# Kernel tuning notes

Measured on AMD Instinct MI355X. Metric: run time of the kernel, lower is better.

The kernel has to match this reference:

```python
"""Two layers of a bidirectional hybrid encoder trunk (Hymba-style parallel head groups).

Each layer:  x += 0.5 * SwiGLU(RMSNorm(x))                      (macaron half-step 1)
             h  = RMSNorm(x); p = h @ W_in  (one combined projection, columns split over groups)
             groups: A 2-D neighbourhood attention | B multi-head latent attention |
                     C differential attention (+ shared T5 bias) | D GQA with 2-D axial rotary
             x += concat(A, B, C, D) @ W_out
             x += 0.5 * SwiGLU(RMSNorm(x))                      (macaron half-step 2)
             x  = RMSNorm(x)                                    (Conformer block-final norm)
Input x: (BATCH, SEQ, D_MODEL) float32.  Output: (BATCH, SEQ, D_MODEL).
Token t sits on a grid at row t // GRID_W, column t % GRID_W.
"""
import math
import jax, jax.numpy as jnp
from jax import lax


D_MODEL = 1024
BATCH = 2
SEQ = 8192
DEPTH = 2

GRID_W = 64
EPS = 1e-6
Q_BLOCK = 128
ROPE_THETA = 10000.0
NEG_INF = -1e30

N_GROUPS = 4
GROUP_WIDTH = D_MODEL // N_GROUPS
MIX_WIDTH = N_GROUPS * GROUP_WIDTH
D_FF = 256 * ((8 * D_MODEL // 3 + 255) // 256)

NA_HEAD_DIM = 64
NA_HEADS = GROUP_WIDTH // NA_HEAD_DIM
NA_KH = 8
NA_KW = 16
MLA_HEADS = 4
MLA_V = GROUP_WIDTH // MLA_HEADS
MLA_NOPE = 64
MLA_ROPE = 32
MLA_Q_RANK = D_MODEL // 4
MLA_KV_RANK = D_MODEL // 8
DIFF_HEADS = 4
DIFF_V = GROUP_WIDTH // DIFF_HEADS
DIFF_QK = DIFF_V // 2
GQA_HEADS = 4
GQA_KV_HEADS = 2
GQA_DIM = GROUP_WIDTH // GQA_HEADS
T5_BUCKETS = 32
T5_MAX_DIST = 128

A_IN = 3 * NA_HEADS * NA_HEAD_DIM
B_IN = MLA_Q_RANK + MLA_KV_RANK + MLA_ROPE
C_IN = 3 * DIFF_HEADS * DIFF_V
D_IN = (GQA_HEADS + 2 * GQA_KV_HEADS) * GQA_DIM
IN_WIDTH = A_IN + B_IN + C_IN + D_IN
IN_SPLITS = [A_IN, A_IN + B_IN, A_IN + B_IN + C_IN]


def rms_norm(x, g):
    xf = x.astype(jnp.float32)
    y = xf * lax.rsqrt(jnp.mean(xf * xf, axis=-1, keepdims=True) + EPS)
    return (y * g.astype(jnp.float32)).astype(x.dtype)


def swiglu(h, w_gate, w_up, w_down):
    return (jax.nn.silu(h @ w_gate) * (h @ w_up)) @ w_down


def rope_angles(pos, dim):
    inv = jnp.exp(-math.log(ROPE_THETA) * jnp.arange(0, dim, 2, dtype=jnp.float32) / dim)
    return pos.astype(jnp.float32)[:, None] * inv[None, :]


def apply_rope(x, ang):
    half = x.shape[-1] // 2
    xf = x.astype(jnp.float32)
    x1, x2 = xf[..., :half], xf[..., half:]
    cos, sin = jnp.cos(ang), jnp.sin(ang)
    return jnp.concatenate([x1 * cos - x2 * sin, x1 * sin + x2 * cos], axis=-1).astype(x.dtype)


def axial_rope(x, ang_row, ang_col):
    half = x.shape[-1] // 2
    return jnp.concatenate([apply_rope(x[..., :half], ang_row), apply_rope(x[..., half:], ang_col)], axis=-1)


def t5_bucket(rel):
    half = T5_BUCKETS // 2
    max_exact = half // 2
    n = jnp.abs(rel)
    large = max_exact + (jnp.log(jnp.maximum(n, 1).astype(jnp.float32) / max_exact)
                         / math.log(T5_MAX_DIST / max_exact) * (half - max_exact)).astype(jnp.int32)
    large = jnp.minimum(large, half - 1)
    return jnp.where(rel > 0, half, 0) + jnp.where(n < max_exact, n, large)


def sweep_query_blocks(block_fn, *q_arrays):
    b, s = q_arrays[0].shape[:2]
    nb = s // Q_BLOCK
    blocks = tuple(jnp.swapaxes(a.reshape((b, nb, Q_BLOCK) + a.shape[2:]), 0, 1) for a in q_arrays)
    out = lax.map(lambda a: block_fn(*a), (jnp.arange(nb, dtype=jnp.int32),) + blocks)
    out = jnp.swapaxes(out, 0, 1)
    return out.reshape((b, s) + out.shape[3:])


def neighbourhood_attention(q, k, v, rpb):
    b, s, h, d = q.shape
    rows = s // GRID_W
    kh = min(NA_KH, rows)
    n_cb = GRID_W // NA_KW
    kb = 2 * NA_KW
    r = jnp.arange(rows)
    row_idx = jnp.clip(r - kh // 2, 0, rows - kh)[:, None] + jnp.arange(kh)[None, :]
    cb_start = jnp.clip(jnp.arange(n_cb) * NA_KW - NA_KW // 2, 0, GRID_W - kb)
    col_idx = cb_start[:, None] + jnp.arange(kb)[None, :]
    q_col = jnp.arange(GRID_W).reshape(n_cb, NA_KW)
    q_start = jnp.clip(q_col - NA_KW // 2, 0, GRID_W - NA_KW)
    kc = col_idx[:, None, :]
    valid = (kc >= q_start[..., None]) & (kc < q_start[..., None] + NA_KW)
    dr = row_idx - r[:, None] + NA_KH - 1
    dc = jnp.clip(kc - q_col[..., None] + NA_KW - 1, 0, 2 * NA_KW - 2)
    bias = rpb[:, dr[:, :, None, None, None], dc[None, None]]
    bias = jnp.transpose(bias, (1, 3, 4, 0, 2, 5)).astype(jnp.float32)
    qg = q.reshape(b, rows, n_cb, NA_KW, h, d)
    kg = k.reshape(b, rows, GRID_W, h, d)[:, row_idx][:, :, :, col_idx]
    vg = v.reshape(b, rows, GRID_W, h, d)[:, row_idx][:, :, :, col_idx]
    logits = jnp.einsum('brcqhd,brkcjhd->brcqhkj', qg, kg,
                        preferred_element_type=jnp.float32) * (d ** -0.5) + bias
    logits = jnp.where(valid[:, :, None, None, :], logits, NEG_INF)
    p = jax.nn.softmax(logits.reshape(logits.shape[:-2] + (kh * kb,)), axis=-1)
    p = p.reshape(logits.shape).astype(v.dtype)
    out = jnp.einsum('brcqhkj,brkcjhd->brcqhd', p, vg)
    return out.reshape(b, s, h, d)


def dense_attention(q, k, v):
    scale = q.shape[-1] ** -0.5

    def block(i, qb):
        logits = jnp.einsum('bqhd,bkhd->bhqk', qb, k, preferred_element_type=jnp.float32) * scale
        p = jax.nn.softmax(logits, axis=-1).astype(v.dtype)
        return jnp.einsum('bhqk,bkhd->bqhd', p, v)

    return sweep_query_blocks(block, q)


def gqa_attention(q, k, v):
    b, s, hq, d = q.shape
    hkv = k.shape[2]
    qg = q.reshape(b, s, hkv, hq // hkv, d)
    scale = d ** -0.5

    def block(i, qb):
        logits = jnp.einsum('bqngd,bknd->bngqk', qb, k, preferred_element_type=jnp.float32) * scale
        p = jax.nn.softmax(logits, axis=-1).astype(v.dtype)
        return jnp.einsum('bngqk,bknd->bqngd', p, v)

    return sweep_query_blocks(block, qg).reshape(b, s, hq, d)


def diff_attention(q, k, v, lam, t5_table):
    s = q.shape[1]
    scale = q.shape[-1] ** -0.5
    kpos = jnp.arange(s, dtype=jnp.int32)

    def block(i, qb):
        qpos = i * Q_BLOCK + jnp.arange(Q_BLOCK, dtype=jnp.int32)
        bias = t5_table[t5_bucket(kpos[None, :] - qpos[:, None])]
        bias = jnp.transpose(bias, (2, 0, 1)).astype(jnp.float32)
        logits = jnp.einsum('bqhmd,bkhmd->bhmqk', qb, k,
                            preferred_element_type=jnp.float32) * scale + bias[None, :, None]
        p = jax.nn.softmax(logits, axis=-1)
        w = (p[:, :, 0] - lam * p[:, :, 1]).astype(v.dtype)
        return jnp.einsum('bhqk,bkhd->bqhd', w, v)

    return sweep_query_blocks(block, q)


def neighbourhood_mixer(p, q_norm, k_norm, rpb, beta):
    b, s, _ = p.shape
    p = p.reshape(b, s, 3, NA_HEADS, NA_HEAD_DIM)
    q = rms_norm(p[:, :, 0], q_norm)
    k = rms_norm(p[:, :, 1], k_norm)
    y = neighbourhood_attention(q, k, p[:, :, 2], rpb)
    return rms_norm(y.reshape(b, s, GROUP_WIDTH), beta)


def mla_mixer(p, q_lat_norm, w_uq, kv_lat_norm, w_ukv, q_norm, k_norm, beta, ang):
    b, s, _ = p.shape
    c_q, c_kv, k_rope = jnp.split(p, [MLA_Q_RANK, MLA_Q_RANK + MLA_KV_RANK], axis=-1)
    q = (rms_norm(c_q, q_lat_norm) @ w_uq).reshape(b, s, MLA_HEADS, MLA_NOPE + MLA_ROPE)
    kv = (rms_norm(c_kv, kv_lat_norm) @ w_ukv).reshape(b, s, MLA_HEADS, MLA_NOPE + MLA_V)
    k_nope, v = kv[..., :MLA_NOPE], kv[..., MLA_NOPE:]
    k_rope = jnp.broadcast_to(k_rope[:, :, None, :], (b, s, MLA_HEADS, MLA_ROPE))
    k = jnp.concatenate([k_nope, k_rope], axis=-1)
    q = rms_norm(q, q_norm)
    k = rms_norm(k, k_norm)
    q = jnp.concatenate([q[..., :MLA_NOPE], apply_rope(q[..., MLA_NOPE:], ang)], axis=-1)
    k = jnp.concatenate([k[..., :MLA_NOPE], apply_rope(k[..., MLA_NOPE:], ang)], axis=-1)
    y = dense_attention(q, k, v)
    return rms_norm(y.reshape(b, s, GROUP_WIDTH), beta)


def diff_mixer(p, q_norm, k_norm, lam_params, subln, t5_table, lambda_init):
    b, s, _ = p.shape
    pq, pk, pv = jnp.split(p, 3, axis=-1)
    q = rms_norm(pq.reshape(b, s, DIFF_HEADS, 2, DIFF_QK), q_norm)
    k = rms_norm(pk.reshape(b, s, DIFF_HEADS, 2, DIFF_QK), k_norm)
    v = pv.reshape(b, s, DIFF_HEADS, DIFF_V)
    lp = lam_params.astype(jnp.float32)
    lam = jnp.exp(jnp.sum(lp[0] * lp[1])) - jnp.exp(jnp.sum(lp[2] * lp[3])) + lambda_init
    y = diff_attention(q, k, v, lam, t5_table)
    y = rms_norm(y, subln) * (1.0 - lambda_init)
    return y.reshape(b, s, GROUP_WIDTH)


def gqa_mixer(p, q_norm, k_norm, beta, ang_row, ang_col):
    b, s, _ = p.shape
    nq = GQA_HEADS * GQA_DIM
    nk = GQA_KV_HEADS * GQA_DIM
    pq, pk, pv = jnp.split(p, [nq, nq + nk], axis=-1)
    q = rms_norm(pq.reshape(b, s, GQA_HEADS, GQA_DIM), q_norm)
    k = rms_norm(pk.reshape(b, s, GQA_KV_HEADS, GQA_DIM), k_norm)
    v = pv.reshape(b, s, GQA_KV_HEADS, GQA_DIM)
    q = axial_rope(q, ang_row, ang_col)
    k = axial_rope(k, ang_row, ang_col)
    y = gqa_attention(q, k, v)
    return rms_norm(y.reshape(b, s, GROUP_WIDTH), beta)


def diff_lambda_init(layer):
    return 0.8 - 0.6 * math.exp(-0.3 * layer)


def setup_inputs(seed: int = 0) -> dict:
    key = jax.random.key(seed)
    ks = iter(jax.random.split(key, 64))
    L = DEPTH

    def nrm(shape, scale):
        return scale * jax.random.normal(next(ks), shape, jnp.float32)

    def gain(shape):
        return 1.0 + nrm(shape, 0.05)

    return {
        'x': nrm((BATCH, SEQ, D_MODEL), 1.0),
        'ffn1_norm': gain((L, D_MODEL)),
        'ffn1_w_gate': nrm((L, D_MODEL, D_FF), D_MODEL ** -0.5),
        'ffn1_w_up': nrm((L, D_MODEL, D_FF), D_MODEL ** -0.5),
        'ffn1_w_down': nrm((L, D_FF, D_MODEL), D_FF ** -0.5),
        'mix_norm': gain((L, D_MODEL)),
        'w_in': nrm((L, D_MODEL, IN_WIDTH), D_MODEL ** -0.5),
        'na_q_norm': gain((L, NA_HEAD_DIM)),
        'na_k_norm': gain((L, NA_HEAD_DIM)),
        'na_rpb': nrm((L, NA_HEADS, 2 * NA_KH - 1, 2 * NA_KW - 1), 0.1),
        'na_beta': gain((L, GROUP_WIDTH)),
        'mla_q_lat_norm': gain((L, MLA_Q_RANK)),
        'mla_w_uq': nrm((L, MLA_Q_RANK, MLA_HEADS * (MLA_NOPE + MLA_ROPE)), MLA_Q_RANK ** -0.5),
        'mla_kv_lat_norm': gain((L, MLA_KV_RANK)),
        'mla_w_ukv': nrm((L, MLA_KV_RANK, MLA_HEADS * (MLA_NOPE + MLA_V)), MLA_KV_RANK ** -0.5),
        'mla_q_norm': gain((L, MLA_NOPE + MLA_ROPE)),
        'mla_k_norm': gain((L, MLA_NOPE + MLA_ROPE)),
        'mla_beta': gain((L, GROUP_WIDTH)),
        'diff_q_norm': gain((L, DIFF_QK)),
        'diff_k_norm': gain((L, DIFF_QK)),
        'diff_lambda': nrm((L, 4, DIFF_QK), 0.1),
        'diff_subln': gain((L, DIFF_V)),
        'gqa_q_norm': gain((L, GQA_DIM)),
        'gqa_k_norm': gain((L, GQA_DIM)),
        'gqa_beta': gain((L, GROUP_WIDTH)),
        'w_out': nrm((L, MIX_WIDTH, D_MODEL), MIX_WIDTH ** -0.5),
        'ffn2_norm': gain((L, D_MODEL)),
        'ffn2_w_gate': nrm((L, D_MODEL, D_FF), D_MODEL ** -0.5),
        'ffn2_w_up': nrm((L, D_MODEL, D_FF), D_MODEL ** -0.5),
        'ffn2_w_down': nrm((L, D_FF, D_MODEL), D_FF ** -0.5),
        'final_norm': gain((L, D_MODEL)),
        't5_bias': nrm((T5_BUCKETS, DIFF_HEADS), 0.1),
    }


def reference(x, ffn1_norm, ffn1_w_gate, ffn1_w_up, ffn1_w_down, mix_norm, w_in,
              na_q_norm, na_k_norm, na_rpb, na_beta,
              mla_q_lat_norm, mla_w_uq, mla_kv_lat_norm, mla_w_ukv, mla_q_norm, mla_k_norm, mla_beta,
              diff_q_norm, diff_k_norm, diff_lambda, diff_subln,
              gqa_q_norm, gqa_k_norm, gqa_beta, w_out,
              ffn2_norm, ffn2_w_gate, ffn2_w_up, ffn2_w_down, final_norm, t5_bias):
    s = x.shape[1]
    t = jnp.arange(s, dtype=jnp.int32)
    ang_seq = rope_angles(t, MLA_ROPE)[None, :, None, :]
    ang_row = rope_angles(t // GRID_W, GQA_DIM // 2)[None, :, None, :]
    ang_col = rope_angles(t % GRID_W, GQA_DIM // 2)[None, :, None, :]
    for l in range(DEPTH):
        x = x + 0.5 * swiglu(rms_norm(x, ffn1_norm[l]), ffn1_w_gate[l], ffn1_w_up[l], ffn1_w_down[l])
        h = rms_norm(x, mix_norm[l])
        pa, pb, pc, pd = jnp.split(h @ w_in[l], IN_SPLITS, axis=-1)
        ya = neighbourhood_mixer(pa, na_q_norm[l], na_k_norm[l], na_rpb[l], na_beta[l])
        yb = mla_mixer(pb, mla_q_lat_norm[l], mla_w_uq[l], mla_kv_lat_norm[l], mla_w_ukv[l],
                       mla_q_norm[l], mla_k_norm[l], mla_beta[l], ang_seq)
        yc = diff_mixer(pc, diff_q_norm[l], diff_k_norm[l], diff_lambda[l], diff_subln[l],
                        t5_bias, diff_lambda_init(l))
        yd = gqa_mixer(pd, gqa_q_norm[l], gqa_k_norm[l], gqa_beta[l], ang_row, ang_col)
        x = x + jnp.concatenate([ya, yb, yc, yd], axis=-1) @ w_out[l]
        x = x + 0.5 * swiglu(rms_norm(x, ffn2_norm[l]), ffn2_w_gate[l], ffn2_w_up[l], ffn2_w_down[l])
        x = rms_norm(x, final_norm[l])
    return x
```

## Files before the change

### kernel.hip

```cpp
#include <hip/hip_runtime.h>
#include <hip/hip_cooperative_groups.h>
#include <cstdio>
#include <cstdint>
namespace cg = cooperative_groups;

#ifndef MK_ENABLE
#define MK_ENABLE 0xFFFFFF
#endif
#define EN(k) ((MK_ENABLE >> (k)) & 1)
#ifndef MK_DUP
#define MK_DUP -1
#endif
#ifndef MK_SPLIT
#define MK_SPLIT 0
#endif

#define LAS __attribute__((address_space(3)))
typedef unsigned short bf16_t;
typedef short bf16x8 __attribute__((ext_vector_type(8)));
typedef float f32x4 __attribute__((ext_vector_type(4)));
typedef float f32x16 __attribute__((ext_vector_type(16)));
typedef unsigned u32x4 __attribute__((ext_vector_type(4)));
typedef unsigned u32x2 __attribute__((ext_vector_type(2)));
typedef float f32x2_t __attribute__((ext_vector_type(2)));
typedef __bf16 bf16x2_t __attribute__((ext_vector_type(2)));

constexpr int BATCH = 2, SEQ = 8192, DM = 1024, MROWS = BATCH * SEQ, DFF = 2816, NIN = 2560, NTILE = SEQ / 64, DEPTH = 2;
constexpr float EPS = 1e-6f;
constexpr float LOG2E = 1.4426950408889634f;
constexpr int NWAVES = 8, NTHREADS = 512;

constexpr size_t MiB = 1u << 20;
constexpr size_t WS_SS0 = 65536;
constexpr size_t WS_SSP = 252 * MiB;
constexpr size_t WS_TAB = 1 * MiB;
constexpr size_t WS_WGU1 = 3 * MiB, WS_WD1 = 14 * MiB, WS_WIN = 19 * MiB + 512 * 1024, WS_WOUT = 24 * MiB + 512 * 1024, WS_WGU2 = 26 * MiB + 512 * 1024, WS_WD2 = 37 * MiB + 512 * 1024;
constexpr size_t WS_WUQ = 43 * MiB, WS_WUKV = 43 * MiB + 256 * 1024;
constexpr size_t WS_XB = 44 * MiB;
constexpr size_t WS_R = 76 * MiB;
constexpr size_t WS_QA = 156 * MiB, WS_KA = 164 * MiB, WS_VA = 172 * MiB, WS_QB = 180 * MiB, WS_KB = 192 * MiB, WS_VB = 204 * MiB;
constexpr size_t WS_QC = 212 * MiB, WS_KC = 220 * MiB, WS_VC = 228 * MiB, WS_QD = 236 * MiB, WS_KD = 244 * MiB, WS_VD = 248 * MiB, WS_END = 256 * MiB;
constexpr int LDS_BYTES = 147456;
constexpr int LDS_MISC = LDS_BYTES - 64;
constexpr size_t WS_BAR = 0, BAR_ZERO_BYTES = 16384;

__device__ __forceinline__ unsigned pk2(float lo, float hi) { f32x2_t v = {lo, hi}; bf16x2_t b = __builtin_convertvector(v, bf16x2_t); return __builtin_bit_cast(unsigned, b); }
__device__ __forceinline__ float bf2f(unsigned short u) { return __uint_as_float(((unsigned)u) << 16); }
__device__ __forceinline__ void unpack8(const u32x4 u, float* v) {
    v[0] = __uint_as_float(u.x << 16); v[1] = __uint_as_float(u.x & 0xffff0000u); v[2] = __uint_as_float(u.y << 16); v[3] = __uint_as_float(u.y & 0xffff0000u);
    v[4] = __uint_as_float(u.z << 16); v[5] = __uint_as_float(u.z & 0xffff0000u); v[6] = __uint_as_float(u.w << 16); v[7] = __uint_as_float(u.w & 0xffff0000u);
}
__device__ __forceinline__ u32x4 pack8(const float* v) { u32x4 u; u.x = pk2(v[0], v[1]); u.y = pk2(v[2], v[3]); u.z = pk2(v[4], v[5]); u.w = pk2(v[6], v[7]); return u; }
__device__ __forceinline__ float wave_sum(float v) {
#pragma unroll
    for (int o = 1; o < 64; o <<= 1) v += __shfl_xor(v, o);
    return v;
}

namespace pg8 {
constexpr int BM = 256, BK = 64, HALF = 128, HTB = HALF * BK * 2, STAGE_BYTES = 8 * HTB, NXCD = 8, WGM = 8;
__host__ __device__ __forceinline__ int lds_byte(int r, int c) { const int st = (r >> 4) * 2 + (c >> 5), rr = r & 15, cc = c & 31, ob = rr * 64 + cc * 2; return st * 1024 + (ob ^ (((ob >> 9) & 1) << 5)); }
__host__ __device__ __forceinline__ void stage_rc(int b, int& R, int& C) { const int st = b / 1024, sb = b % 1024, swz = sb ^ (((sb >> 9) & 1) << 5); R = (st >> 1) * 16 + swz / 64; C = (st & 1) * 32 + (swz % 64) / 2; }
__host__ __device__ __forceinline__ int perm32(int rho) { const int n = rho >> 4, i = rho & 15; return 8 * (i >> 2) + 4 * n + (i & 3); }
struct Unit { int pm, pn; };
struct Gemm { const bf16_t* A; const bf16_t* Bt; int M, N, K; };
struct StaticOrder {
    int nM, nN, nwg, G, c;
    __host__ __device__ void init(int M, int N, int G_, int c_) { nM = M / BM; nN = N / BM; nwg = nM * nN; G = G_; c = c_; }
    __host__ __device__ bool next(int i, Unit& u) const {
        const long L = (long)i * G + c; if (L >= nwg) return false;
        int wgid = (int)L; { const int q = nwg / NXCD, r = nwg % NXCD, xcd = wgid % NXCD, off = wgid / NXCD; wgid = (xcd < r ? xcd * (q + 1) : r * (q + 1) + (xcd - r) * q) + off; }
        const int nig = WGM * nN, gid = wgid / nig, fm = gid * WGM, gsz = (nM - fm) < WGM ? (nM - fm) : WGM;
        u.pm = fm + ((wgid % nig) % gsz); u.pn = (wgid % nig) / gsz; return true;
    }
    __device__ __forceinline__ void a_ready(const Unit&) const {}
    __device__ __forceinline__ void done(const Unit&) const {}
};

__device__ __forceinline__ float sum16(const float* p) {
    const f32x4 a = *(const f32x4*)p, b = *(const f32x4*)(p + 4), c = *(const f32x4*)(p + 8), d = *(const f32x4*)(p + 12);
    return (((a[0] + a[1]) + (a[2] + a[3])) + ((b[0] + b[1]) + (b[2] + b[3]))) + (((c[0] + c[1]) + (c[2] + c[3])) + ((d[0] + d[1]) + (d[2] + d[3])));
}
struct RowScale {
    const float* ss1; const float* ssp; const float* ssgp;
    __device__ __forceinline__ float get(int row) const {
        const float s = ss1 ? ss1[row] : sum16(ssp + (size_t)row * 16);
        float rs = 1.0f / sqrtf(s * (1.0f / DM) + EPS);
        if (ssgp) { const float rsn = 1.0f / sqrtf(rs * rs * sum16(ssgp + (size_t)row * 16) * (1.0f / DM) + EPS); rs *= rsn; }
        return rs;
    }
};

struct EpiSwiGLU {
    static constexpr bool PERM = true, AFTER_DRAIN = false;
    bf16_t* O; RowScale rsc;
    __device__ __forceinline__ void operator()(const f32x4 (&acc)[2][2][4][2], const Unit& u, int wr, int wc, int fr, int fq) const {
        const int row0 = u.pm * BM + wr * 64 + fr, col0 = u.pn * HALF + wc * 32 + 8 * fq;
#pragma unroll
        for (int ai = 0; ai < 2; ++ai)
#pragma unroll
            for (int m = 0; m < 4; ++m) {
                const int row = row0 + ai * HALF + m * 16; const float rs = rsc.get(row);
                float a[8];
#pragma unroll
                for (int n = 0; n < 2; ++n)
#pragma unroll
                    for (int i = 0; i < 4; ++i) {
                        const float g = acc[ai][0][m][n][i] * rs, up = acc[ai][1][m][n][i] * rs;
                        const float sg = g * __builtin_amdgcn_rcpf(1.0f + __builtin_amdgcn_exp2f(-g * LOG2E));
                        a[n * 4 + i] = sg * up;
                    }
                *(u32x4*)(O + (size_t)row * DFF + col0) = pack8(a);
            }
    }
};
struct EpiScaleBf16 {
    static constexpr bool PERM = true, AFTER_DRAIN = false;
    bf16_t* O; int ldo; RowScale rsc;
    __device__ __forceinline__ void operator()(const f32x4 (&acc)[2][2][4][2], const Unit& u, int wr, int wc, int fr, int fq) const {
        const int row0 = u.pm * BM + wr * 64 + fr, col0 = u.pn * BM + wc * 32 + 8 * fq;
#pragma unroll
        for (int ai = 0; ai < 2; ++ai)
#pragma unroll
            for (int m = 0; m < 4; ++m) {
                const int row = row0 + ai * HALF + m * 16; const float rs = rsc.get(row);
#pragma unroll
                for (int bj = 0; bj < 2; ++bj) {
                    float a[8];
#pragma unroll
                    for (int n = 0; n < 2; ++n)
#pragma unroll
                        for (int i = 0; i < 4; ++i) a[n * 4 + i] = acc[ai][bj][m][n][i] * rs;
                    *(u32x4*)(O + (size_t)row * ldo + col0 + bj * HALF) = pack8(a);
                }
            }
    }
};
struct EpiResid {
    static constexpr bool PERM = false, AFTER_DRAIN = false;
    const float* base; const float* bss; const float* bg; float alpha; float* out; bf16_t* outb; float* ss_out; const float* gf; float* ssg_out;
    __device__ __forceinline__ void operator()(const f32x4 (&acc)[2][2][4][2], const Unit& u, int wr, int wc, int fr, int fq) const {
        const int row0 = u.pm * BM + wr * 64 + fr, col0 = u.pn * BM + wc * 32 + 4 * fq;
#pragma unroll
        for (int ai = 0; ai < 2; ++ai)
#pragma unroll
            for (int m = 0; m < 4; ++m) {
                const int row = row0 + ai * HALF + m * 16; const size_t off = (size_t)row * DM + col0;
                float brs = 1.0f; if (bss) brs = 1.0f / sqrtf(sum16(bss + (size_t)row * 16) * (1.0f / DM) + EPS);
                float s = 0.f, sg = 0.f;
#pragma unroll
                for (int bj = 0; bj < 2; ++bj)
#pragma unroll
                    for (int n = 0; n < 2; ++n) {
                        const int co = bj * HALF + n * 16;
                        f32x4 b = *(const f32x4*)(base + off + co);
                        if (bss) { const f32x4 g = *(const f32x4*)(bg + col0 + co); b = b * g * brs; }
                        const f32x4 v = b + acc[ai][bj][m][n] * alpha;
                        *(f32x4*)(out + off + co) = v;
                        u32x2 w; w.x = pk2(v[0], v[1]); w.y = pk2(v[2], v[3]); *(u32x2*)(outb + off + co) = w;
                        s += (v[0] * v[0] + v[1] * v[1]) + (v[2] * v[2] + v[3] * v[3]);
                        if (gf) { const f32x4 g2 = *(const f32x4*)(gf + col0 + co); const f32x4 t = v * g2; sg += (t[0] * t[0] + t[1] * t[1]) + (t[2] * t[2] + t[3] * t[3]); }
                    }
                s += __shfl_xor(s, 16); s += __shfl_xor(s, 32);
                if (fq == 0) ss_out[(size_t)row * 16 + u.pn * 4 + wc] = s;
                if (gf) { sg += __shfl_xor(sg, 16); sg += __shfl_xor(sg, 32); if (fq == 0) ssg_out[(size_t)row * 16 + u.pn * 4 + wc] = sg; }
            }
    }
};

template <class Epi, class Sched, bool ALIGN_EPI = false, bool SP2 = false>
__device__ __forceinline__ void gemm_phase(LAS unsigned char* lds, const Gemm g, const Sched& S, const Epi& E, const int tid) {
    const int wid = __builtin_amdgcn_readfirstlane(tid >> 6), lane = tid & 63, wr = wid >> 2, wc = wid & 3, fr = lane & 15, fq = lane >> 4;
    const int K = g.K, nt = K / BK;
    unsigned voffA[2], voffB[2];
#pragma unroll
    for (int i = 0; i < 2; ++i) { int R, C; stage_rc(tid * 16 + i * 8192, R, C); const int Rb = Epi::PERM ? ((R & ~31) + perm32(R & 31)) : R;
        voffA[i] = (unsigned)(R * K + C) * 2u; voffB[i] = (unsigned)(Rb * K + C) * 2u; }
    const size_t kstep = (size_t)(BK * 2);
    const size_t hstep = (size_t)HALF * K * 2;
    const size_t tstep = 2 * hstep;
    const unsigned ldsw = (unsigned)wid * 1024u;
    const int aoff = lds_byte(wr * 64 + fr, fq * 8), boff = lds_byte(wc * 32 + fr, fq * 8);
#define PG8_SA(b, h) (((b) * 2 + (h)) * HTB)
#define PG8_SB(b, h) ((4 + (b) * 2 + (h)) * HTB)
#define PG8_STAGE(bufoff, gbase, voff) do { _Pragma("unroll") for (int _i = 0; _i < 2; ++_i) \
        __builtin_amdgcn_global_load_lds((const unsigned*)((const char*)(gbase) + (voff)[_i]), (LAS unsigned*)(lds + (bufoff) + ldsw + _i * 8192), 16, 0, 0); } while (0)
#define PG8_LDA(dst, b, h) do { _Pragma("unroll") for (int m = 0; m < 4; ++m) _Pragma("unroll") for (int k = 0; k < 2; ++k) dst[m][k] = *(const LAS bf16x8*)(lds + PG8_SA(b, h) + aoff + m * 2048 + k * 1024); } while (0)
#define PG8_LDB(dst, b, h) do { _Pragma("unroll") for (int n = 0; n < 2; ++n) _Pragma("unroll") for (int k = 0; k < 2; ++k) dst[n][k] = *(const LAS bf16x8*)(lds + PG8_SB(b, h) + boff + n * 2048 + k * 1024); } while (0)
#define PG8_MMA(ai, bj, At, Bt) do { __builtin_amdgcn_s_setprio(1); _Pragma("unroll") for (int m = 0; m < 4; ++m) _Pragma("unroll") for (int n = 0; n < 2; ++n) _Pragma("unroll") for (int k = 0; k < 2; ++k) \
        acc[ai][bj][m][n] = __builtin_amdgcn_mfma_f32_16x16x32_bf16(Bt[n][k], At[m][k], acc[ai][bj][m][n], 0, 0, 0); __builtin_amdgcn_s_setprio(0); } while (0)
#define PG8_WAIT_V(n) asm volatile("s_waitcnt vmcnt(" #n ")" ::: "memory")
#define PG8_WAIT_L(n) asm volatile("s_waitcnt lgkmcnt(" #n ")" ::: "memory")
#define PG8_BAR __builtin_amdgcn_s_barrier()
#define PG8_SCHED __builtin_amdgcn_sched_barrier(0)
    Unit cur, nxt; int ui = 0;
    if (!S.next(0, cur)) return;
    f32x4 acc[2][2][4][2];
#pragma unroll
    for (int a = 0; a < 2; ++a)
#pragma unroll
        for (int b = 0; b < 2; ++b)
#pragma unroll
            for (int m = 0; m < 4; ++m)
#pragma unroll
                for (int n = 0; n < 2; ++n) acc[a][b][m][n] = (f32x4){0.f, 0.f, 0.f, 0.f};
    bf16x8 At[4][2], B0[2][2], B1[2][2];
    const char* cA = (const char*)g.A + (size_t)cur.pm * tstep; const char* cB = (const char*)g.Bt + (size_t)cur.pn * tstep;
    S.a_ready(cur);
    if constexpr (SP2) {
        PG8_STAGE(PG8_SB(0, 0), cB, voffB); PG8_STAGE(PG8_SB(0, 1), cB + hstep, voffB); PG8_STAGE(PG8_SA(0, 0), cA, voffA); PG8_STAGE(PG8_SA(0, 1), cA + hstep, voffA);
        if (wr == 1) PG8_BAR;
        PG8_WAIT_V(2); PG8_BAR;
        PG8_STAGE(PG8_SB(1, 0), cB + kstep, voffB); PG8_STAGE(PG8_SA(1, 0), cA + kstep, voffA); PG8_STAGE(PG8_SB(1, 1), cB + hstep + kstep, voffB);
        PG8_WAIT_V(6); PG8_BAR;
    } else {
        PG8_STAGE(PG8_SB(0, 0), cB, voffB); PG8_STAGE(PG8_SA(0, 0), cA, voffA); PG8_STAGE(PG8_SB(0, 1), cB + hstep, voffB); PG8_STAGE(PG8_SA(0, 1), cA + hstep, voffA);
        if (wr == 1) PG8_BAR;
        PG8_WAIT_V(4); PG8_BAR;
        PG8_STAGE(PG8_SB(1, 0), cB + kstep, voffB); PG8_STAGE(PG8_SA(1, 0), cA + kstep, voffA); PG8_STAGE(PG8_SB(1, 1), cB + hstep + kstep, voffB);
        PG8_WAIT_V(6); PG8_BAR;
    }
    for (;;) {
        const bool has_next = S.next(ui + 1, nxt);
        const char* nA = has_next ? (const char*)g.A + (size_t)nxt.pm * tstep : cA; const char* nB = has_next ? (const char*)g.Bt + (size_t)nxt.pn * tstep : cB;
        for (int t = 0; t < nt; t += 2) {
            const bool last = (t == nt - 2);
            const char* a1 = cA + (size_t)(t + 1) * kstep;
            const char* a2 = last ? nA : cA + (size_t)(t + 2) * kstep; const char* b2 = last ? nB : cB + (size_t)(t + 2) * kstep;
            const char* a3 = a2 + kstep; const char* b3 = b2 + kstep;
            if (last && has_next) S.a_ready(nxt);
            if constexpr (SP2) {
            PG8_LDB(B0, 0, 0); PG8_LDB(B1, 0, 1); PG8_SCHED; PG8_LDA(At, 0, 0); PG8_STAGE(PG8_SA(1, 1), a1 + hstep, voffA);
            PG8_WAIT_V(8); PG8_WAIT_L(0); PG8_BAR; PG8_MMA(0, 0, At, B0); PG8_MMA(0, 1, At, B1); PG8_BAR; PG8_SCHED;
            PG8_LDA(At, 0, 1); PG8_STAGE(PG8_SB(0, 0), b2, voffB); PG8_STAGE(PG8_SB(0, 1), b2 + hstep, voffB); PG8_STAGE(PG8_SA(0, 0), a2, voffA);
            PG8_WAIT_V(8); PG8_WAIT_L(0); PG8_BAR; PG8_MMA(1, 0, At, B0); PG8_MMA(1, 1, At, B1); PG8_BAR; PG8_SCHED;
            PG8_LDB(B0, 1, 0); PG8_LDB(B1, 1, 1); PG8_SCHED; PG8_LDA(At, 1, 0); PG8_STAGE(PG8_SA(0, 1), a2 + hstep, voffA);
            PG8_WAIT_V(8); PG8_WAIT_L(0); PG8_BAR; PG8_MMA(0, 0, At, B0); PG8_MMA(0, 1, At, B1); PG8_BAR; PG8_SCHED;
            PG8_LDA(At, 1, 1); PG8_STAGE(PG8_SB(1, 0), b3, voffB); PG8_STAGE(PG8_SB(1, 1), b3 + hstep, voffB); PG8_STAGE(PG8_SA(1, 0), a3, voffA);
            PG8_WAIT_V(8); PG8_WAIT_L(0); PG8_BAR; PG8_MMA(1, 0, At, B0); PG8_MMA(1, 1, At, B1); PG8_BAR; PG8_SCHED;
            } else {
            PG8_LDB(B0, 0, 0); PG8_SCHED; PG8_LDA(At, 0, 0); PG8_STAGE(PG8_SA(1, 1), a1 + hstep, voffA);
            PG8_WAIT_L(8); PG8_BAR; PG8_WAIT_L(0); PG8_MMA(0, 0, At, B0); PG8_BAR; PG8_SCHED;
            PG8_LDB(B1, 0, 1); PG8_STAGE(PG8_SB(0, 0), b2, voffB);
            PG8_BAR; PG8_WAIT_L(0); PG8_MMA(0, 1, At, B1); PG8_BAR;
            PG8_LDA(At, 0, 1); PG8_STAGE(PG8_SA(0, 0), a2, voffA);
            PG8_BAR; PG8_WAIT_L(0); PG8_MMA(1, 0, At, B0); PG8_BAR; PG8_SCHED;
            PG8_STAGE(PG8_SB(0, 1), b2 + hstep, voffB);
            PG8_WAIT_V(6); PG8_BAR; PG8_MMA(1, 1, At, B1); PG8_BAR;
            PG8_LDB(B0, 1, 0); PG8_SCHED; PG8_LDA(At, 1, 0); PG8_STAGE(PG8_SA(0, 1), a2 + hstep, voffA);
            PG8_WAIT_L(8); PG8_BAR; PG8_WAIT_L(0); PG8_MMA(0, 0, At, B0); PG8_BAR; PG8_SCHED;
            PG8_LDB(B1, 1, 1); PG8_STAGE(PG8_SB(1, 0), b3, voffB);
            PG8_BAR; PG8_WAIT_L(0); PG8_MMA(0, 1, At, B1); PG8_BAR;
            PG8_LDA(At, 1, 1); PG8_STAGE(PG8_SA(1, 0), a3, voffA);
            PG8_BAR; PG8_WAIT_L(0); PG8_MMA(1, 0, At, B0); PG8_BAR; PG8_SCHED;
            PG8_STAGE(PG8_SB(1, 1), b3 + hstep, voffB);
            PG8_WAIT_V(6); PG8_BAR; PG8_MMA(1, 1, At, B1); PG8_BAR;
            }
        }
        if constexpr (ALIGN_EPI) { if (wr == 0) PG8_BAR; }
        if constexpr (!Epi::AFTER_DRAIN) { E(acc, cur, wr, wc, fr, fq); S.done(cur); }
        if (!has_next) break;
#pragma unroll
        for (int a = 0; a < 2; ++a)
#pragma unroll
            for (int b = 0; b < 2; ++b)
#pragma unroll
                for (int m = 0; m < 4; ++m)
#pragma unroll
                    for (int n = 0; n < 2; ++n) acc[a][b][m][n] = (f32x4){0.f, 0.f, 0.f, 0.f};
        cur = nxt; cA = nA; cB = nB; ++ui;
        if constexpr (ALIGN_EPI) { if (wr == 1) PG8_BAR; }
    }
    PG8_WAIT_V(0);
    if constexpr (!ALIGN_EPI) { if (wr == 0) PG8_BAR; }
    PG8_BAR;
#undef PG8_SA
#undef PG8_SB
#undef PG8_STAGE
#undef PG8_LDA
#undef PG8_LDB
#undef PG8_MMA
#undef PG8_WAIT_V
#undef PG8_WAIT_L
#undef PG8_BAR
#undef PG8_SCHED
}
}

#define RLX_AGENT __ATOMIC_RELAXED, __HIP_MEMORY_SCOPE_AGENT
#define XB_TMO      128
#define XB_XCNT(j)  (256  + 64 * (j))
#define XB_XSUB(j)  (1280 + 64 * (j))
#define XB_XGEN(j)  (2304 + 64 * (j))
#define XB_TOP      3328
#define XB_TOPGEN   3392
#define XCD_BAR_WORDS 3456
#define XB_SPIN_CAP (1u << 20)

__device__ __forceinline__ unsigned xb_ld(unsigned* p)              { return __hip_atomic_load(p, __ATOMIC_RELAXED, __HIP_MEMORY_SCOPE_AGENT); }
__device__ __forceinline__ unsigned xb_add(unsigned* p, unsigned v) { return __hip_atomic_fetch_add(p, v, __ATOMIC_RELAXED, __HIP_MEMORY_SCOPE_AGENT); }
__device__ __forceinline__ unsigned xb_xcc_id() { return (unsigned)__builtin_amdgcn_s_getreg((3 << 11) | 20) & 0xFu; }
#define XB_SPIN(cond, bar) do { unsigned _sp = 0; while (cond) { __builtin_amdgcn_s_sleep(1); \
    if ((++_sp & 255u) == 0u) { if (xb_ld(&(bar)[XB_TMO])) break; if (_sp > XB_SPIN_CAP) { atomicAdd(&(bar)[XB_TMO], 1u); break; } } } } while (0)

struct XcdBarrier {
    unsigned* bar; unsigned x;
    volatile LAS unsigned* st;
};

__device__ __forceinline__ XcdBarrier xcd_barrier_post(unsigned* bar, volatile LAS unsigned* st) {
    XcdBarrier b; b.bar = bar; b.x = xb_xcc_id(); b.st = st;
    if (threadIdx.x == 0) (void)xb_add(&bar[XB_XCNT(b.x)], 1u);
    return b;
}
__device__ __forceinline__ void xcd_barrier_complete(unsigned* bar, unsigned x, unsigned& nloc, unsigned& nx) {
    const unsigned G = gridDim.x * gridDim.y * gridDim.z;
    unsigned sum, cnt, mine, sp = 0u;
    for (;;) {
        sum = 0u; cnt = 0u; mine = 0u;
#pragma unroll
        for (unsigned j = 0; j < 16; ++j) { const unsigned c = xb_ld(&bar[XB_XCNT(j)]); sum += c; cnt += (c > 0u) ? 1u : 0u; mine = (j == x) ? c : mine; }
        if (sum == G) break;
        __builtin_amdgcn_s_sleep(1);
        if ((++sp & 255u) == 0u) { if (xb_ld(&bar[XB_TMO])) break; if (sp > XB_SPIN_CAP) { atomicAdd(&bar[XB_TMO], 1u); break; } }
    }
    nloc = mine > 0u ? mine : 1u; nx = cnt > 0u ? cnt : 1u;
}

__device__ __forceinline__ void xcd_barrier(const XcdBarrier& b) {
    asm volatile("s_waitcnt vmcnt(0)" ::: "memory");
    __syncthreads();
    if (threadIdx.x == 0) {
        unsigned* bar = b.bar;
        __builtin_amdgcn_s_waitcnt(0);
        unsigned nloc = b.st[0], nx = b.st[1];
        if (nloc == 0u) { xcd_barrier_complete(bar, b.x, nloc, nx); b.st[0] = nloc; b.st[1] = nx; }
        const unsigned old = xb_add(&bar[XB_XSUB(b.x)], 1u);
        const unsigned gen = old / nloc;
        if (old + 1u == (gen + 1u) * nloc) {
            __builtin_amdgcn_fence(__ATOMIC_RELEASE, "agent");
            asm volatile("s_waitcnt vmcnt(0)" ::: "memory");
            const unsigned og = xb_add(&bar[XB_TOP], 1u);
            const unsigned tg = og / nx;
            if (og + 1u == (tg + 1u) * nx) xb_add(&bar[XB_TOPGEN], 1u);
            else XB_SPIN(xb_ld(&bar[XB_TOPGEN]) == tg, bar);
            __builtin_amdgcn_fence(__ATOMIC_ACQUIRE, "agent");
            xb_add(&bar[XB_XGEN(b.x)], 1u);
            asm volatile("s_waitcnt vmcnt(0)" ::: "memory");
        } else {
            XB_SPIN(xb_ld(&bar[XB_XGEN(b.x)]) == gen, bar);
            __builtin_amdgcn_fence(__ATOMIC_ACQUIRE, "agent");
            asm volatile("s_waitcnt vmcnt(0)" ::: "memory");
        }
    }
    __syncthreads();
}


struct Params { const float* in[32]; float* out; unsigned char* ws; int ph_lo, ph_hi; };
enum { I_X = 0, I_F1N, I_F1G, I_F1U, I_F1D, I_MIXN, I_WIN, I_NAQN, I_NAKN, I_NARPB, I_NABETA, I_MLAQLN, I_MLAWUQ, I_MLAKVLN, I_MLAWUKV, I_MLAQN, I_MLAKN, I_MLABETA,
       I_DQN, I_DKN, I_DLAM, I_DSUBLN, I_GQN, I_GKN, I_GBETA, I_WOUT, I_F2N, I_F2G, I_F2U, I_F2D, I_FINN, I_T5 };
__host__ __device__ __forceinline__ float lambda_init(int l) { return l == 0 ? 0.2f : 0.35550906f; }

typedef const __attribute__((address_space(4))) Params* KParams;
typedef const float* const __attribute__((address_space(4)))* InPtr;
struct Ctx {
    KParams kp; LAS unsigned char* lds; int tid, lane, wave, G, bid;
    __device__ __forceinline__ float* ssp(int k) const { return (float*)(kp->ws + WS_SSP + (size_t)k * MiB); }
    __device__ __forceinline__ float* ss0() const { return (float*)(kp->ws + WS_SS0); }
    __device__ __forceinline__ bf16_t* wsb(size_t off) const { return (bf16_t*)(kp->ws + off); }
};

__device__ __forceinline__ float gain_for(const Ctx& c, int job, int l, int k) {
    InPtr in = c.kp->in;
    switch (job) {
        case 0: { float g = in[I_F1N][l * DM + k]; if (l > 0) g *= in[I_FINN][(l - 1) * DM + k]; return g; }
        case 2: return in[I_MIXN][l * DM + k];
        case 3: { const int gidx = k >> 8, kk = k & 255;
                  if (gidx == 0) return in[I_NABETA][l * 256 + kk];
                  if (gidx == 1) return in[I_MLABETA][l * 256 + kk];
                  if (gidx == 2) return in[I_DSUBLN][l * 64 + (kk & 63)] * (1.0f - lambda_init(l));
                  return in[I_GBETA][l * 256 + kk]; }
        case 4: return in[I_F2N][l * DM + k];
        case 6: return in[I_MLAQLN][l * 256 + k];
        case 7: return in[I_MLAKVLN][l * 128 + k];
        default: return 1.0f;
    }
}
__device__ __forceinline__ void tr_item64(const Ctx& c, const float* W0, const float* W1, int Nsrc, int sc0, int sc1, bf16_t* WT, int K, int n0, int k0, int job, int l, LAS float* scr) {
    const int lane = c.lane, hh = (lane & 15) >> 3, cc = 4 * (lane & 7);
    const float* W = hh ? W1 : W0; const int sc = hh ? sc1 : sc0;
    f32x4 v[16];
#pragma unroll
    for (int i = 0; i < 16; ++i) { const int kk = 4 * i + (lane >> 4);
        v[i] = (f32x4){0.f, 0.f, 0.f, 0.f}; if (sc >= 0) v[i] = *(const f32x4*)(W + (size_t)(k0 + kk) * Nsrc + sc + cc); }
#pragma unroll
    for (int i = 0; i < 16; ++i) { const int kk = 4 * i + (lane >> 4); LAS float* d = scr + kk * 65 + 4 * (lane & 15);
        d[0] = v[i][0]; d[1] = v[i][1]; d[2] = v[i][2]; d[3] = v[i][3]; }
    asm volatile("s_waitcnt lgkmcnt(0)" ::: "memory");
    const int ch = lane & 7;
    float g[8];
#pragma unroll
    for (int i = 0; i < 8; ++i) g[i] = gain_for(c, job, l, k0 + 8 * ch + i);
#pragma unroll
    for (int j = 0; j < 8; ++j) { const int n = (lane >> 3) + 8 * j; const LAS float* s = scr + (8 * ch) * 65 + n;
        u32x4 o; o.x = pk2(s[0 * 65] * g[0], s[1 * 65] * g[1]); o.y = pk2(s[2 * 65] * g[2], s[3 * 65] * g[3]); o.z = pk2(s[4 * 65] * g[4], s[5 * 65] * g[5]); o.w = pk2(s[6 * 65] * g[6], s[7 * 65] * g[7]);
        *(u32x4*)(WT + (size_t)(n0 + n) * K + k0 + 8 * ch) = o; }
    asm volatile("s_waitcnt lgkmcnt(0)" ::: "memory");
}
__device__ __forceinline__ void wconv_layer(const Ctx& c, int l) {
    LAS float* scr = (LAS float*)(c.lds + c.wave * 16640);
    const int gw = c.bid * NWAVES + c.wave, NGW = c.G * NWAVES;
    constexpr int C0 = 16 * 88, C1 = 44 * 16, C2 = 16 * 40, C3 = 16 * 16, C6 = 4 * 6, C7 = 2 * 8;
    constexpr int NITEMS = 2 * C0 + 2 * C1 + C2 + C3 + C6 + C7;
    InPtr in = c.kp->in;
    for (int it = gw; it < NITEMS; it += NGW) {
        int r = it;
        if (r < C0 || (r >= C0 + C1 + C2 + C3 && r < 2 * C0 + C1 + C2 + C3)) {
            const bool second = r >= C0; if (second) r -= C0 + C1 + C2 + C3;
            const int nblk = 88, kb = r / nblk, nb = r % nblk, pn = nb >> 2, blk = nb & 3;
            const float* Wg = second ? in[I_F2G] : in[I_F1G]; const float* Wu = second ? in[I_F2U] : in[I_F1U];
            const float* W = (blk < 2 ? Wg : Wu) + (size_t)l * DM * DFF; const int sc = 128 * pn + 64 * (blk & 1);
            tr_item64(c, W, W, DFF, sc, sc + 32, c.wsb(second ? WS_WGU2 : WS_WGU1), DM, 64 * nb, 64 * kb, second ? 4 : 0, l, scr);
            continue;
        }
        r -= C0;
        if (r < C1) { const int kb = r / 16, nb = r % 16; const float* W = in[I_F1D] + (size_t)l * DFF * DM; tr_item64(c, W, W, DM, 64 * nb, 64 * nb + 32, c.wsb(WS_WD1), DFF, 64 * nb, 64 * kb, 1, l, scr); continue; }
        r -= C1;
        if (r < C2) { const int kb = r / 40, nb = r % 40, n0 = 64 * nb;
            const float* W = in[I_WIN] + (size_t)l * DM * 2464; int sc[2];
#pragma unroll
            for (int hh = 0; hh < 2; ++hh) { const int n = n0 + 32 * hh; sc[hh] = n < 1184 ? n : (n < 1280 ? -1 : n - 96); }
            tr_item64(c, W, W, 2464, sc[0], sc[1], c.wsb(WS_WIN), DM, n0, 64 * kb, 2, l, scr); continue; }
        r -= C2;
        if (r < C3) { const int kb = r / 16, nb = r % 16; const float* W = in[I_WOUT] + (size_t)l * DM * DM; tr_item64(c, W, W, DM, 64 * nb, 64 * nb + 32, c.wsb(WS_WOUT), DM, 64 * nb, 64 * kb, 3, l, scr); continue; }
        r -= C3; r -= C0;
        if (r < C1) { const int kb = r / 16, nb = r % 16; const float* W = in[I_F2D] + (size_t)l * DFF * DM; tr_item64(c, W, W, DM, 64 * nb, 64 * nb + 32, c.wsb(WS_WD2), DFF, 64 * nb, 64 * kb, 5, l, scr); continue; }
        r -= C1;
        if (r < C6) { const int kb = r / 6, nb = r % 6; const float* W = in[I_MLAWUQ] + (size_t)l * 256 * 384; tr_item64(c, W, W, 384, 64 * nb, 64 * nb + 32, c.wsb(WS_WUQ), 256, 64 * nb, 64 * kb, 6, l, scr); continue; }
        r -= C6;
        { const int kb = r / 8, nb = r % 8; const float* W = in[I_MLAWUKV] + (size_t)l * 128 * 512; tr_item64(c, W, W, 512, 64 * nb, 64 * nb + 32, c.wsb(WS_WUKV), 128, 64 * nb, 64 * kb, 7, l, scr); }
    }
}
__device__ __forceinline__ void prologue(const Ctx& c) {
    const int gt = c.bid * NTHREADS + c.tid, NGT = c.G * NTHREADS;
    for (int i = gt; i < SEQ * 16; i += NGT) {
        const int pos = i >> 4, fi = i & 15;
        const float inv = expf(-9.210340371976184f * (float)(2 * fi) / 32.0f);
        const float ang = (float)pos * inv;
        const double a = (double)ang * 0.15915494309189535;
        const double fr = a - rint(a);
        const float f = (float)fr;
        float2 cs; cs.x = __builtin_amdgcn_cosf(f); cs.y = __builtin_amdgcn_sinf(f);
        ((float2*)(c.kp->ws + WS_TAB))[i] = cs;
    }
    const int gw = c.bid * NWAVES + c.wave, NGW = c.G * NWAVES;
    const float* x = c.kp->in[I_X]; bf16_t* xb = c.wsb(WS_XB); float* ss0 = c.ss0();
    for (int row = gw; row < MROWS; row += NGW) {
        const f32x4* xr = (const f32x4*)(x + (size_t)row * DM) + c.lane; float s = 0.f;
#pragma unroll
        for (int j = 0; j < 4; ++j) { const f32x4 v = xr[64 * j]; s += (v[0] * v[0] + v[1] * v[1]) + (v[2] * v[2] + v[3] * v[3]);
            u32x2 w; w.x = pk2(v[0], v[1]); w.y = pk2(v[2], v[3]); *((u32x2*)(xb + (size_t)row * DM) + c.lane + 64 * j) = w; }
        s = wave_sum(s); if (c.lane == 0) ss0[row] = s;
    }
    wconv_layer(c, 0);
}

constexpr int PL_VS = 0, PL_CQ = 36864, PL_CKV = 70656, PL_KR = 88064, PL_RSQ = 96256, PL_RSKV = 96512;
__device__ __forceinline__ void vt_write(const Ctx& c, int nh, bf16_t* Vbase, int kvh0, int tt) {
    const LAS bf16_t* VS = (const LAS bf16_t*)(c.lds + PL_VS);
    const int kc = c.tid >> 6, d = c.tid & 63;
    for (int h = 0; h < nh; ++h) {
        unsigned short e[8];
#pragma unroll
        for (int j = 0; j < 8; ++j) { const int key = 16 * (kc >> 1) + 8 * (j >> 2) + 4 * (kc & 1) + (j & 3); e[j] = VS[(h * 64 + key) * 72 + d]; }
        u32x4 o; o.x = e[0] | ((unsigned)e[1] << 16); o.y = e[2] | ((unsigned)e[3] << 16); o.z = e[4] | ((unsigned)e[5] << 16); o.w = e[6] | ((unsigned)e[7] << 16);
        *(u32x4*)(Vbase + ((size_t)(kvh0 + h) * NTILE + tt) * 4096 + (kc * 64 + d) * 8) = o;
    }
}
__device__ __forceinline__ void prep_unit(const Ctx& c, int l, int T) {
    InPtr in = c.kp->in;
    const int tid = c.tid, tok = tid >> 3, sub = tid & 7, b = T >> 7, tt = T & 127, t = tt * 64 + tok;
    const bf16_t* prow = c.wsb(WS_R) + (size_t)(T * 64 + tok) * NIN;
    LAS bf16_t* VS = (LAS bf16_t*)(c.lds + PL_VS);
    LAS bf16_t* CQ = (LAS bf16_t*)(c.lds + PL_CQ);
    LAS bf16_t* CKV = (LAS bf16_t*)(c.lds + PL_CKV);
    LAS float* KR = (LAS float*)(c.lds + PL_KR);
    LAS float* RSQ = (LAS float*)(c.lds + PL_RSQ);
    LAS float* RSKV = (LAS float*)(c.lds + PL_RSKV);
    const float2* tab = (const float2*)(c.kp->ws + WS_TAB);
    {
        float ssq = 0.f;
#pragma unroll
        for (int i = 0; i < 4; ++i) { const u32x4 u = *(const u32x4*)(prow + 768 + 64 * i + 8 * sub); float v[8]; unpack8(u, v);
#pragma unroll
            for (int j = 0; j < 8; ++j) ssq += v[j] * v[j];
            *(LAS u32x4*)(CQ + tok * 264 + 64 * i + 8 * sub) = u; }
        ssq += __shfl_xor(ssq, 1); ssq += __shfl_xor(ssq, 2); ssq += __shfl_xor(ssq, 4);
        if (sub == 0) RSQ[tok] = 1.0f / sqrtf(ssq * (1.0f / 256.0f) + EPS);
        float ssk = 0.f;
#pragma unroll
        for (int i = 0; i < 2; ++i) { const u32x4 u = *(const u32x4*)(prow + 1024 + 64 * i + 8 * sub); float v[8]; unpack8(u, v);
#pragma unroll
            for (int j = 0; j < 8; ++j) ssk += v[j] * v[j];
            *(LAS u32x4*)(CKV + tok * 136 + 64 * i + 8 * sub) = u; }
        ssk += __shfl_xor(ssk, 1); ssk += __shfl_xor(ssk, 2); ssk += __shfl_xor(ssk, 4);
        if (sub == 0) RSKV[tok] = 1.0f / sqrtf(ssk * (1.0f / 128.0f) + EPS);
        if (sub < 4) { const u32x4 u = *(const u32x4*)(prow + 1152 + 8 * sub); float v[8]; unpack8(u, v);
#pragma unroll
            for (int j = 0; j < 8; ++j) KR[tok * 32 + 8 * sub + j] = v[j]; }
    }
    {
        const float* qg = in[I_NAQN] + l * 64 + sub * 8; const float* kg = in[I_NAKN] + l * 64 + sub * 8;
        bf16_t* QA = c.wsb(WS_QA); bf16_t* KA = c.wsb(WS_KA);
#pragma unroll
        for (int h = 0; h < 4; ++h) {
            float v[8], o[8]; unpack8(*(const u32x4*)(prow + h * 64 + sub * 8), v);
            float s = 0.f;
#pragma unroll
            for (int j = 0; j < 8; ++j) s += v[j] * v[j];
            s += __shfl_xor(s, 1); s += __shfl_xor(s, 2); s += __shfl_xor(s, 4);
            float rs = (1.0f / sqrtf(s * (1.0f / 64.0f) + EPS)) * (0.125f * LOG2E);
#pragma unroll
            for (int j = 0; j < 8; ++j) o[j] = v[j] * rs * qg[j];
            *(u32x4*)(QA + ((size_t)(b * 4 + h) * SEQ + t) * 64 + sub * 8) = pack8(o);
            unpack8(*(const u32x4*)(prow + 256 + h * 64 + sub * 8), v);
            s = 0.f;
#pragma unroll
            for (int j = 0; j < 8; ++j) s += v[j] * v[j];
            s += __shfl_xor(s, 1); s += __shfl_xor(s, 2); s += __shfl_xor(s, 4);
            rs = 1.0f / sqrtf(s * (1.0f / 64.0f) + EPS);
#pragma unroll
            for (int j = 0; j < 8; ++j) o[j] = v[j] * rs * kg[j];
            *(u32x4*)(KA + ((size_t)(b * 4 + h) * NTILE + tt) * 4096 + (sub * 64 + tok) * 8) = pack8(o);
            *(LAS u32x4*)(VS + (h * 64 + tok) * 72 + sub * 8) = *(const u32x4*)(prow + 512 + h * 64 + sub * 8);
        }
    }
    __syncthreads();
    vt_write(c, 4, c.wsb(WS_VA), b * 4, tt);
    __syncthreads();
    {
        const int lane = c.lane, l15 = lane & 15, fq = lane >> 4;
        const bf16_t* Wuq = c.wsb(WS_WUQ); const bf16_t* Wukv = c.wsb(WS_WUKV);
        for (int it = 0; it < 4; ++it) {
            const int task = c.wave + 8 * it;
            if (task < 16) {
                const int mt = task & 3, h = task >> 2, tokl = 16 * mt + l15, tq = tt * 64 + tokl, bh = b * 4 + h;
                f32x4 acc[6];
#pragma unroll
                for (int nt = 0; nt < 6; ++nt) acc[nt] = (f32x4){0.f, 0.f, 0.f, 0.f};
#pragma unroll
                for (int ks = 0; ks < 8; ++ks) {
                    const bf16x8 bfrag = *(const LAS bf16x8*)(CQ + tokl * 264 + 32 * ks + 8 * fq);
#pragma unroll
                    for (int nt = 0; nt < 6; ++nt) {
                        const bf16x8 afrag = *(const bf16x8*)(Wuq + (size_t)(h * 96 + 16 * nt + l15) * 256 + 32 * ks + 8 * fq);
                        acc[nt] = __builtin_amdgcn_mfma_f32_16x16x32_bf16(afrag, bfrag, acc[nt], 0, 0, 0);
                    }
                }
                const float rsq = RSQ[tokl]; float s = 0.f;
#pragma unroll
                for (int nt = 0; nt < 6; ++nt) { acc[nt] = acc[nt] * rsq; s += (acc[nt][0] * acc[nt][0] + acc[nt][1] * acc[nt][1]) + (acc[nt][2] * acc[nt][2] + acc[nt][3] * acc[nt][3]); }
                s += __shfl_xor(s, 16); s += __shfl_xor(s, 32);
                const float rh = 1.0f / sqrtf(s * (1.0f / 96.0f) + EPS);
                const float* gq = in[I_MLAQN] + l * 96 + 4 * fq;
#pragma unroll
                for (int nt = 0; nt < 6; ++nt) { const f32x4 g = *(const f32x4*)(gq + 16 * nt); acc[nt] = acc[nt] * g * rh; }
#pragma unroll
                for (int r = 0; r < 4; ++r) { const float2 cs = tab[tq * 16 + 4 * fq + r]; const float x1 = acc[4][r], x2 = acc[5][r]; acc[4][r] = x1 * cs.x - x2 * cs.y; acc[5][r] = x1 * cs.y + x2 * cs.x; }
                const float sc = 0.10206207261596577f * LOG2E;
                bf16_t* qo = c.wsb(WS_QB) + ((size_t)bh * SEQ + tq) * 96 + 4 * fq;
#pragma unroll
                for (int nt = 0; nt < 6; ++nt) { u32x2 w; w.x = pk2(acc[nt][0] * sc, acc[nt][1] * sc); w.y = pk2(acc[nt][2] * sc, acc[nt][3] * sc); *(u32x2*)(qo + 16 * nt) = w; }
            } else {
                const int tk = task - 16, mt = tk & 3, h = tk >> 2, tokl = 16 * mt + l15, tq = tt * 64 + tokl, bh = b * 4 + h;
                f32x4 acc[8];
#pragma unroll
                for (int nt = 0; nt < 8; ++nt) acc[nt] = (f32x4){0.f, 0.f, 0.f, 0.f};
#pragma unroll
                for (int ks = 0; ks < 4; ++ks) {
                    const bf16x8 bfrag = *(const LAS bf16x8*)(CKV + tokl * 136 + 32 * ks + 8 * fq);
#pragma unroll
                    for (int nt = 0; nt < 8; ++nt) {
                        const bf16x8 afrag = *(const bf16x8*)(Wukv + (size_t)(h * 128 + 16 * nt + l15) * 128 + 32 * ks + 8 * fq);
                        acc[nt] = __builtin_amdgcn_mfma_f32_16x16x32_bf16(afrag, bfrag, acc[nt], 0, 0, 0);
                    }
                }
                const float rskv = RSKV[tokl];
#pragma unroll
                for (int nt = 0; nt < 8; ++nt) acc[nt] = acc[nt] * rskv;
                f32x4 kr1 = *(const LAS f32x4*)(KR + tokl * 32 + 4 * fq), kr2 = *(const LAS f32x4*)(KR + tokl * 32 + 16 + 4 * fq);
                float s = (kr1[0] * kr1[0] + kr1[1] * kr1[1]) + (kr1[2] * kr1[2] + kr1[3] * kr1[3]) + (kr2[0] * kr2[0] + kr2[1] * kr2[1]) + (kr2[2] * kr2[2] + kr2[3] * kr2[3]);
#pragma unroll
                for (int nt = 0; nt < 4; ++nt) s += (acc[nt][0] * acc[nt][0] + acc[nt][1] * acc[nt][1]) + (acc[nt][2] * acc[nt][2] + acc[nt][3] * acc[nt][3]);
                s += __shfl_xor(s, 16); s += __shfl_xor(s, 32);
                const float rh = 1.0f / sqrtf(s * (1.0f / 96.0f) + EPS);
                const float* gk = in[I_MLAKN] + l * 96 + 4 * fq;
#pragma unroll
                for (int nt = 0; nt < 4; ++nt) { const f32x4 g = *(const f32x4*)(gk + 16 * nt); acc[nt] = acc[nt] * g * rh; }
                kr1 = kr1 * *(const f32x4*)(gk + 64) * rh; kr2 = kr2 * *(const f32x4*)(gk + 80) * rh;
#pragma unroll
                for (int r = 0; r < 4; ++r) { const float2 cs = tab[tq * 16 + 4 * fq + r]; const float x1 = kr1[r], x2 = kr2[r]; kr1[r] = x1 * cs.x - x2 * cs.y; kr2[r] = x1 * cs.y + x2 * cs.x; }
                bf16_t* kt = c.wsb(WS_KB) + ((size_t)bh * NTILE + tt) * 6144 + tokl * 8 + (fq & 1) * 4;
#pragma unroll
                for (int nt = 0; nt < 4; ++nt) { u32x2 w; w.x = pk2(acc[nt][0], acc[nt][1]); w.y = pk2(acc[nt][2], acc[nt][3]); *(u32x2*)(kt + (2 * nt + (fq >> 1)) * 512) = w; }
                { u32x2 w; w.x = pk2(kr1[0], kr1[1]); w.y = pk2(kr1[2], kr1[3]); *(u32x2*)(kt + (8 + (fq >> 1)) * 512) = w;
                  w.x = pk2(kr2[0], kr2[1]); w.y = pk2(kr2[2], kr2[3]); *(u32x2*)(kt + (10 + (fq >> 1)) * 512) = w; }
#pragma unroll
                for (int nt = 4; nt < 8; ++nt) { u32x2 w; w.x = pk2(acc[nt][0], acc[nt][1]); w.y = pk2(acc[nt][2], acc[nt][3]); *(LAS u32x2*)(VS + (h * 64 + tokl) * 72 + 16 * (nt - 4) + 4 * fq) = w; }
            }
        }
    }
    __syncthreads();
    vt_write(c, 4, c.wsb(WS_VB), b * 4, tt);
    __syncthreads();
    {
        const float* qg = in[I_DQN] + l * 32 + (sub & 3) * 8; const float* kg = in[I_DKN] + l * 32 + (sub & 3) * 8;
        bf16_t* QC = c.wsb(WS_QC); bf16_t* KC = c.wsb(WS_KC);
#pragma unroll
        for (int h = 0; h < 4; ++h) {
            float v[8], o[8]; unpack8(*(const u32x4*)(prow + 1280 + h * 64 + sub * 8), v);
            float s = 0.f;
#pragma unroll
            for (int j = 0; j < 8; ++j) s += v[j] * v[j];
            s += __shfl_xor(s, 1); s += __shfl_xor(s, 2);
            float rs = (1.0f / sqrtf(s * (1.0f / 32.0f) + EPS)) * (0.17677669529663687f * LOG2E);
#pragma unroll
            for (int j = 0; j < 8; ++j) o[j] = v[j] * rs * qg[j];
            *(u32x4*)(QC + ((size_t)(b * 4 + h) * SEQ + t) * 64 + sub * 8) = pack8(o);
            unpack8(*(const u32x4*)(prow + 1280 + 256 + h * 64 + sub * 8), v);
            s = 0.f;
#pragma unroll
            for (int j = 0; j < 8; ++j) s += v[j] * v[j];
            s += __shfl_xor(s, 1); s += __shfl_xor(s, 2);
            rs = 1.0f / sqrtf(s * (1.0f / 32.0f) + EPS);
#pragma unroll
            for (int j = 0; j < 8; ++j) o[j] = v[j] * rs * kg[j];
            *(u32x4*)(KC + ((size_t)(b * 4 + h) * NTILE + tt) * 4096 + (sub * 64 + tok) * 8) = pack8(o);
            *(LAS u32x4*)(VS + (h * 64 + tok) * 72 + sub * 8) = *(const u32x4*)(prow + 1280 + 512 + h * 64 + sub * 8);
        }
    }
    __syncthreads();
    vt_write(c, 4, c.wsb(WS_VC), b * 4, tt);
    __syncthreads();
    {
        const float* qg = in[I_GQN] + l * 64 + sub * 8; const float* kg = in[I_GKN] + l * 64 + sub * 8;
        bf16_t* QD = c.wsb(WS_QD); bf16_t* KD = c.wsb(WS_KD);
        const int pos = (sub < 4) ? (t >> 6) : (t & 63); const bool first = (sub & 2) == 0;
        float cs_c[8], cs_s[8];
#pragma unroll
        for (int j = 0; j < 8; ++j) { const float2 cs = tab[pos * 16 + 8 * (sub & 1) + j]; cs_c[j] = cs.x; cs_s[j] = cs.y; }
#pragma unroll
        for (int h = 0; h < 6; ++h) {
            const bool isq = h < 4;
            float v[8], o[8]; unpack8(*(const u32x4*)(prow + 2048 + h * 64 + sub * 8), v);
            float s = 0.f;
#pragma unroll
            for (int j = 0; j < 8; ++j) s += v[j] * v[j];
            s += __shfl_xor(s, 1); s += __shfl_xor(s, 2); s += __shfl_xor(s, 4);
            const float rs = 1.0f / sqrtf(s * (1.0f / 64.0f) + EPS);
            const float* g = isq ? qg : kg;
#pragma unroll
            for (int j = 0; j < 8; ++j) v[j] = v[j] * rs * g[j];
            const float sc = isq ? 0.125f * LOG2E : 1.0f;
#pragma unroll
            for (int j = 0; j < 8; ++j) { const float pv = __shfl_xor(v[j], 2); o[j] = (first ? (v[j] * cs_c[j] - pv * cs_s[j]) : (pv * cs_s[j] + v[j] * cs_c[j])) * sc; }
            if (isq) *(u32x4*)(QD + ((size_t)(b * 4 + h) * SEQ + t) * 64 + sub * 8) = pack8(o);
            else *(u32x4*)(KD + ((size_t)(b * 2 + (h - 4)) * NTILE + tt) * 4096 + (sub * 64 + tok) * 8) = pack8(o);
        }
#pragma unroll
        for (int h = 0; h < 2; ++h) *(LAS u32x4*)(VS + (h * 64 + tok) * 72 + sub * 8) = *(const u32x4*)(prow + 2048 + 384 + h * 64 + sub * 8);
    }
    __syncthreads();
    vt_write(c, 2, c.wsb(WS_VD), b * 2, tt);
    __syncthreads();
}

namespace att {
constexpr int SLOT_K = 12288, SLOT = 20480, LUT_OFF = 69632, PARK_OFF = 73728;
struct Args { const bf16_t* Q; const bf16_t* K; const bf16_t* V; bf16_t* Y; int ycol, kv_shift, nkvh; const float* lut_src; const float* lam_src; float lam_init; };
__device__ __forceinline__ int crow(int r, int hi) { return (r & 3) + 8 * (r >> 2) + 4 * hi; }
__device__ __forceinline__ int iclamp(int v, int lo, int hi) { return v < lo ? lo : (v > hi ? hi : v); }
__device__ __forceinline__ void glds16(const bf16_t* src, LAS unsigned char* dst) { __builtin_amdgcn_global_load_lds((const unsigned*)src, (LAS unsigned*)dst, 16, 0, 0); }

__device__ __forceinline__ float max2f(float a, float b) { return __builtin_amdgcn_fmed3f(a, b, __builtin_inff()); }
template <int MODE, int DQK>
__device__ __forceinline__ void unit(const Args& a, int bh, int qb, LAS unsigned char* lds, const int tid) {
    constexpr int NQF = DQK / 16, NMAP = (MODE == 1) ? 2 : 1, FPM = NQF / NMAP, NKP = DQK / 8, NP = NKP + 8, NPW = (NP + 7) / 8, KT_ELEMS = DQK * 64;
    constexpr float THR = 5.0f;
    const int lane = tid & 63, r32 = lane & 31, hi = lane >> 5, w = __builtin_amdgcn_readfirstlane(tid >> 6);
    const int b = bh >> 2, h = bh & 3, kvh = b * a.nkvh + (h >> a.kv_shift);
    const int qrow = qb * 256 + 32 * w + r32;
    int t_lo = 0, t_hi = NTILE, my_lo = 0, my_hi = NTILE, myr = 0;
    if (MODE == 2) { const int r0 = qb * 4; t_lo = iclamp(r0 - 4, 0, 120); t_hi = iclamp(r0 + 3 - 4, 0, 120) + 8; myr = r0 + (w >> 1); my_lo = iclamp(myr - 4, 0, 120); my_hi = my_lo + 8; }
    const int NT = t_hi - t_lo;
    LAS float* lut = (LAS float*)(lds + LUT_OFF);
    if (MODE == 1) {
        for (int i = tid; i < 257; i += NTHREADS) { const int rel = i - 128, n = rel < 0 ? -rel : rel;
            int large = 8 + (int)(logf((float)(n < 1 ? 1 : n) / 8.0f) / 2.772588722239781f * 8.0f); large = large > 15 ? 15 : large;
            const int bucket = (rel > 0 ? 16 : 0) + (n < 8 ? n : large);
            lut[i] = a.lut_src[bucket * 4 + h] * LOG2E; }
    }
    if (MODE == 2) { for (int i = tid; i < 465; i += NTHREADS) lut[i] = a.lut_src[h * 465 + i] * LOG2E; }
    bf16x8 qf[NQF];
    { const bf16_t* qp = a.Q + ((size_t)bh * SEQ + qrow) * DQK + 8 * hi;
#pragma unroll
      for (int d0 = 0; d0 < NQF; ++d0) qf[d0] = *(const bf16x8*)(qp + 16 * d0); }
    float mrun[NMAP], lrun[NMAP]; f32x16 o[NMAP][2]; f32x16 negm = f32x16{};
#pragma unroll
    for (int mp = 0; mp < NMAP; ++mp) { mrun[mp] = 0.f; lrun[mp] = 0.f; o[mp][0] = f32x16{}; o[mp][1] = f32x16{}; }
    bool started = false;
    const bf16_t* Kt = a.K + (size_t)kvh * NTILE * KT_ELEMS; const bf16_t* Vt = a.V + (size_t)kvh * NTILE * 4096;
#define ATT_ISSUE(t, slot) do { _Pragma("unroll") for (int j_ = 0; j_ < NPW; ++j_) { int p_ = w + 8 * j_; if (p_ >= NP) p_ -= 8; \
        if (p_ < NKP) glds16(Kt + (size_t)(t) * KT_ELEMS + p_ * 512 + lane * 8, lds + (slot) * SLOT + p_ * 1024); \
        else glds16(Vt + (size_t)(t) * 4096 + (p_ - NKP) * 512 + lane * 8, lds + (slot) * SLOT + SLOT_K + (p_ - NKP) * 1024); } } while (0)
    ATT_ISSUE(t_lo, 0);
    if (NT > 1) ATT_ISSUE(t_lo + 1, 1);
    int slot = 0;
    for (int i = 0; i < NT; ++i) {
        if (i + 1 < NT) { if constexpr (NPW == 2) asm volatile("s_waitcnt vmcnt(2)" ::: "memory"); else asm volatile("s_waitcnt vmcnt(3)" ::: "memory"); }
        else asm volatile("s_waitcnt vmcnt(0)" ::: "memory");
        asm volatile("s_waitcnt lgkmcnt(0)" ::: "memory"); __builtin_amdgcn_s_barrier(); asm volatile("" ::: "memory");
        if (i + 2 < NT) { const int s2 = slot >= 1 ? slot - 1 : 2; ATT_ISSUE(t_lo + i + 2, s2); }
        const int t = t_lo + i;
        if (MODE != 2 || (t >= my_lo && t < my_hi)) {
            const LAS unsigned char* ks = lds + slot * SLOT + hi * 1024 + r32 * 16;
            const LAS unsigned char* vs = lds + slot * SLOT + SLOT_K + hi * 1024 + r32 * 16;
#pragma unroll
            for (int mp = 0; mp < NMAP; ++mp) {
                bf16x8 kf[2 * FPM];
#pragma unroll
                for (int d = 0; d < FPM; ++d) { const int d0 = mp * FPM + d; kf[2 * d] = *(const LAS bf16x8*)(ks + d0 * 2048); kf[2 * d + 1] = *(const LAS bf16x8*)(ks + d0 * 2048 + 512); }
                f32x16 c0, c1; const float mneg = -mrun[mp];
                if (MODE == 0) { c0 = negm; c1 = negm; }
                if (MODE == 1) {
                    const int qw0 = qb * 256 + 32 * w, d_lo = 64 * t - (qw0 + 31), d_hi = 64 * t + 63 - qw0;
                    if (d_hi <= -128 || d_lo >= 128) { const float v = lut[d_lo >= 128 ? 256 : 0] + mneg;
#pragma unroll
                        for (int r = 0; r < 16; ++r) c0[r] = v;
                        c1 = c0; }
                    else {
#pragma unroll
                        for (int r = 0; r < 16; ++r) { const int rel = 64 * t + crow(r, hi) - qrow; c0[r] = lut[iclamp(rel, -128, 128) + 128] + mneg; c1[r] = lut[iclamp(rel + 32, -128, 128) + 128] + mneg; } }
                }
                if (MODE == 2) {
                    const int qc = 32 * (w & 1) + r32, qs = iclamp(qc - 8, 0, 48), dr = t - myr + 7;
#pragma unroll
                    for (int r = 0; r < 16; ++r) { const int kc = crow(r, hi), kc2 = kc + 32;
                        const bool v1 = (kc >= qs) && (kc < qs + 16), v2 = (kc2 >= qs) && (kc2 < qs + 16);
                        c0[r] = v1 ? lut[dr * 31 + (kc - qc + 15)] + mneg : -1e30f; c1[r] = v2 ? lut[dr * 31 + (kc2 - qc + 15)] + mneg : -1e30f; }
                }
                __builtin_amdgcn_sched_barrier(0);
                f32x16 p0 = __builtin_amdgcn_mfma_f32_32x32x16_bf16(kf[0], qf[mp * FPM], c0, 0, 0, 0);
                f32x16 p1 = __builtin_amdgcn_mfma_f32_32x32x16_bf16(kf[1], qf[mp * FPM], c1, 0, 0, 0);
#pragma unroll
                for (int d = 1; d < FPM; ++d) { p0 = __builtin_amdgcn_mfma_f32_32x32x16_bf16(kf[2 * d], qf[mp * FPM + d], p0, 0, 0, 0); p1 = __builtin_amdgcn_mfma_f32_32x32x16_bf16(kf[2 * d + 1], qf[mp * FPM + d], p1, 0, 0, 0); }
                bf16x8 vf[8];
#pragma unroll
                for (int q8 = 0; q8 < 8; ++q8) vf[q8] = *(const LAS bf16x8*)(vs + (q8 & 3) * 2048 + (q8 >> 2) * 512);
                __builtin_amdgcn_sched_barrier(0);
                float ma = max2f(p0[0], p1[0]), mb = max2f(p0[1], p1[1]);
#pragma unroll
                for (int r = 2; r < 16; r += 2) { ma = max2f(ma, max2f(p0[r], p1[r])); mb = max2f(mb, max2f(p0[r + 1], p1[r + 1])); }
                float rm = max2f(ma, mb);
                { auto rr = __builtin_amdgcn_permlane32_swap(__float_as_uint(rm), __float_as_uint(rm), false, false); rm = max2f(__uint_as_float(rr[0]), __uint_as_float(rr[1])); }
                if (!started || __any(rm > THR)) {
                    const float dl = started ? fmaxf(rm, 0.f) : rm;
                    mrun[mp] += dl;
#pragma unroll
                    for (int r = 0; r < 16; ++r) { p0[r] -= dl; p1[r] -= dl; }
                    const float alpha = __builtin_amdgcn_exp2f(-dl);
                    lrun[mp] *= alpha; o[mp][0] = o[mp][0] * alpha; o[mp][1] = o[mp][1] * alpha;
                    if (MODE == 0) {
#pragma unroll
                        for (int r = 0; r < 16; ++r) negm[r] = -mrun[mp];
                    }
                }
                float rs0 = 0.f, rs1 = 0.f;
#pragma unroll
                for (int r = 0; r < 16; ++r) { p0[r] = __builtin_amdgcn_exp2f(p0[r]); p1[r] = __builtin_amdgcn_exp2f(p1[r]); rs0 += p0[r]; rs1 += p1[r]; }
                lrun[mp] += rs0 + rs1;
                u32x4 pw[4];
#pragma unroll
                for (int j = 0; j < 4; ++j) { pw[0][j] = pk2(p0[2 * j], p0[2 * j + 1]); pw[1][j] = pk2(p0[8 + 2 * j], p0[9 + 2 * j]); pw[2][j] = pk2(p1[2 * j], p1[2 * j + 1]); pw[3][j] = pk2(p1[8 + 2 * j], p1[9 + 2 * j]); }
#pragma unroll
                for (int k4 = 0; k4 < 4; ++k4) {
                    o[mp][0] = __builtin_amdgcn_mfma_f32_32x32x16_bf16(vf[k4], __builtin_bit_cast(bf16x8, pw[k4]), o[mp][0], 0, 0, 0);
                    o[mp][1] = __builtin_amdgcn_mfma_f32_32x32x16_bf16(vf[4 + k4], __builtin_bit_cast(bf16x8, pw[k4]), o[mp][1], 0, 0, 0); }
            }
            started = true;
        }
        slot = slot == 2 ? 0 : slot + 1;
    }
#undef ATT_ISSUE
#pragma unroll
    for (int mp = 0; mp < NMAP; ++mp) lrun[mp] += __shfl_xor(lrun[mp], 32);
    f32x16 val[2];
    if (MODE == 1) {
        float s1 = 0.f, s2 = 0.f;
        for (int i = 0; i < 32; ++i) { s1 += a.lam_src[i] * a.lam_src[32 + i]; s2 += a.lam_src[64 + i] * a.lam_src[96 + i]; }
        const float lam = expf(s1) - expf(s2) + a.lam_init;
        const float i0 = 1.0f / lrun[0], i1 = lam / lrun[NMAP - 1];
        val[0] = o[0][0] * i0 - o[NMAP - 1][0] * i1; val[1] = o[0][1] * i0 - o[NMAP - 1][1] * i1;
        float s = 0.f;
#pragma unroll
        for (int r = 0; r < 16; ++r) s += val[0][r] * val[0][r] + val[1][r] * val[1][r];
        s += __shfl_xor(s, 32);
        const float rn = 1.0f / sqrtf(s * (1.0f / 64.0f) + EPS);
        val[0] = val[0] * rn; val[1] = val[1] * rn;
    } else { const float i0 = 1.0f / lrun[0]; val[0] = o[0][0] * i0; val[1] = o[0][1] * i0; }
    bf16_t* yp = a.Y + ((size_t)(b * SEQ + qrow)) * DM + a.ycol + h * 64 + 4 * hi;
#pragma unroll
    for (int db = 0; db < 2; ++db)
#pragma unroll
        for (int g = 0; g < 4; ++g) { u32x2 wv; wv.x = pk2(val[db][4 * g], val[db][4 * g + 1]); wv.y = pk2(val[db][4 * g + 2], val[db][4 * g + 3]); *(u32x2*)(yp + 32 * db + 8 * g) = wv; }
    asm volatile("s_waitcnt lgkmcnt(0)" ::: "memory"); __builtin_amdgcn_s_barrier(); asm volatile("" ::: "memory");
}

#define ATT_WAITV(n) asm volatile("s_waitcnt vmcnt(" #n ") lgkmcnt(0)\n\ts_barrier" ::: "memory")
__device__ __forceinline__ void wait_bar_n(int n) {
    if (n == 0) ATT_WAITV(0); else if (n == 1) ATT_WAITV(1); else if (n == 2) ATT_WAITV(2); else if (n == 3) ATT_WAITV(3); else ATT_WAITV(4);
}
template <int DQK> struct PipeCfg {
    static constexpr int KSLOT = DQK * 128, VSLOT = 8192, KRING = 0, VRING = 3 * KSLOT, NKP = DQK / 8, NKW = (NKP + 7) / 8, KT_ELEMS = DQK * 64;
};
struct PipeState { float mrun, lrun, cb; f32x16 negm; };
__device__ __forceinline__ void bias_tile(f32x16& C0, f32x16& C1, const LAS float* lut, int t, int qrow, int hi, float mrun) {
#pragma unroll
    for (int r = 0; r < 16; ++r) { const int rel = 64 * t + crow(r, hi) - qrow; C0[r] = lut[iclamp(rel, -128, 128) + 128] - mrun; C1[r] = lut[iclamp(rel + 32, -128, 128) + 128] - mrun; }
}
template <int DQK, int F0, int NF, bool BIAS>
__device__ __forceinline__ void pipe_step(int t, f32x16& C0, f32x16& C1, f32x16& P0, f32x16& P1, f32x16 (&o)[2], bf16x8 (&kf)[2 * NF], const bf16x8 (&qf)[NF],
                                          PipeState& st, LAS unsigned char* lds, const bf16_t* Kt, const bf16_t* Vt, int lane, int w, int frag_off,
                                          const LAS float* lut, int qw0, int qrow, int hi, float cL, float cR) {
    typedef PipeCfg<DQK> Cf;
    constexpr int NKF = 2 * NF, NT = NTILE, GPG = (8 + NKF - 1) / NKF;
    constexpr float THR = 5.0f;
    const int sv_prev = (t - 1) & 3, sk_next = (t + 1) % 3;
    const LAS unsigned char* vs = lds + Cf::VRING + sv_prev * Cf::VSLOT + frag_off;
    const LAS unsigned char* kn = lds + Cf::KRING + sk_next * Cf::KSLOT + frag_off + F0 * 2048;
    bf16x8 vf[8]; u32x4 pw[4]; float sacc = 0.f;
    bool near = false;
    if (BIAS) {
        const int d_lo = 64 * t - (qw0 + 31), d_hi = 64 * t + 63 - qw0;
        near = !(d_hi <= -128 || d_lo >= 128);
        if (near) bias_tile(C0, C1, lut, t, qrow, hi, st.mrun);
        else { const float ct = d_lo >= 128 ? cR : cL;
            if (ct != st.cb) { st.cb = ct;
#pragma unroll
                for (int r = 0; r < 16; ++r) st.negm[r] = ct - st.mrun; } }
    }
    __builtin_amdgcn_sched_barrier(0);
#pragma unroll
    for (int g = 0; g < NKF; ++g) {
        if (g >= NKF - 4) { const int q8 = g - (NKF - 4); vf[q8] = *(const LAS bf16x8*)(vs + q8 * 2048); }
        __builtin_amdgcn_sched_barrier(0);
        const int d = g >> 1;
        if (d == 0) {
            if (BIAS && near) { if ((g & 1) == 0) C0 = __builtin_amdgcn_mfma_f32_32x32x16_bf16(kf[g], qf[d], C0, 0, 0, 0); else C1 = __builtin_amdgcn_mfma_f32_32x32x16_bf16(kf[g], qf[d], C1, 0, 0, 0); }
            else { if ((g & 1) == 0) C0 = __builtin_amdgcn_mfma_f32_32x32x16_bf16(kf[g], qf[d], st.negm, 0, 0, 0); else C1 = __builtin_amdgcn_mfma_f32_32x32x16_bf16(kf[g], qf[d], st.negm, 0, 0, 0); }
        } else { if ((g & 1) == 0) C0 = __builtin_amdgcn_mfma_f32_32x32x16_bf16(kf[g], qf[d], C0, 0, 0, 0); else C1 = __builtin_amdgcn_mfma_f32_32x32x16_bf16(kf[g], qf[d], C1, 0, 0, 0); }
#pragma unroll
        for (int gg = 0; gg < GPG; ++gg) { const int grp = g * GPG + gg;
            if (grp < 8) {
                if (grp < 4) { sacc += (P0[4 * grp] + P0[4 * grp + 1]) + (P0[4 * grp + 2] + P0[4 * grp + 3]); pw[grp >> 1][2 * (grp & 1)] = pk2(P0[4 * grp], P0[4 * grp + 1]); pw[grp >> 1][2 * (grp & 1) + 1] = pk2(P0[4 * grp + 2], P0[4 * grp + 3]); }
                else { const int e = 4 * (grp - 4); sacc += (P1[e] + P1[e + 1]) + (P1[e + 2] + P1[e + 3]); pw[grp >> 1][2 * (grp & 1)] = pk2(P1[e], P1[e + 1]); pw[grp >> 1][2 * (grp & 1) + 1] = pk2(P1[e + 2], P1[e + 3]); }
                asm volatile("" : "+v"(sacc)); asm volatile("" : "+v"(pw[grp >> 1]));
            } }
        __builtin_amdgcn_sched_barrier(0);
    }
    st.lrun += sacc;
    if (t + 3 < NT) {
#pragma unroll
        for (int j = 0; j < Cf::NKW; ++j) { int p = w + 8 * j; if (p >= Cf::NKP) p -= 8;
            glds16(Kt + (size_t)(t + 3) * Cf::KT_ELEMS + p * 512 + lane * 8, lds + Cf::KRING + (t % 3) * Cf::KSLOT + p * 1024); }
    }
    if (t + 2 < NT) glds16(Vt + (size_t)(t + 2) * 4096 + w * 512 + lane * 8, lds + Cf::VRING + ((t + 2) & 3) * Cf::VSLOT + w * 1024);
    float alpha = 1.0f; bool resc = false;
    {
        int ia = max(max(__float_as_int(C0[0]), __float_as_int(C0[1])), __float_as_int(C1[0])), ib = max(max(__float_as_int(C0[2]), __float_as_int(C0[3])), __float_as_int(C1[1]));
        ia = max(max(ia, __float_as_int(C1[2])), __float_as_int(C1[3]));
#pragma unroll
        for (int r = 4; r < 16; r += 4) { ia = max(max(ia, __float_as_int(C0[r])), __float_as_int(C0[r + 1])); ib = max(max(ib, __float_as_int(C0[r + 2])), __float_as_int(C0[r + 3]));
            ia = max(max(ia, __float_as_int(C1[r])), __float_as_int(C1[r + 1])); ib = max(max(ib, __float_as_int(C1[r + 2])), __float_as_int(C1[r + 3])); }
        int im = max(ia, ib);
        { auto rr = __builtin_amdgcn_permlane32_swap((unsigned)im, (unsigned)im, false, false); im = max((int)rr[0], (int)rr[1]); }
        if (__builtin_expect(__any(im > __float_as_int(THR)), 0)) {
            const float rm = __int_as_float(im), dl = rm > 0.f ? rm : 0.f;
            st.mrun += dl;
#pragma unroll
            for (int r = 0; r < 16; ++r) { C0[r] -= dl; C1[r] -= dl; }
#pragma unroll
            for (int r = 0; r < 16; ++r) st.negm[r] = st.cb - st.mrun;
            alpha = __builtin_amdgcn_exp2f(-dl); st.lrun *= alpha; resc = true;
        }
    }
    __builtin_amdgcn_sched_barrier(0);
#pragma unroll
    for (int g = 0; g < 8; ++g) {
        if (t + 1 < NT) {
            constexpr int G0 = (NKF >= 12) ? 1 : 2;
            if (g >= G0 && 2 * (g - G0) < NKF) { const int f = g - G0; kf[2 * f] = *(const LAS bf16x8*)(kn + f * 2048); kf[2 * f + 1] = *(const LAS bf16x8*)(kn + f * 2048 + 512); }
        }
        if (g < 2) { vf[4 + 2 * g] = *(const LAS bf16x8*)(vs + (2 * g) * 2048 + 512); vf[5 + 2 * g] = *(const LAS bf16x8*)(vs + (2 * g + 1) * 2048 + 512); }
        __builtin_amdgcn_sched_barrier(0);
        const int k4 = g & 3, db = g >> 2;
        o[db] = __builtin_amdgcn_mfma_f32_32x32x16_bf16(vf[g], __builtin_bit_cast(bf16x8, pw[k4]), o[db], 0, 0, 0);
        if (g < 4) {
#pragma unroll
            for (int e = 0; e < 4; ++e) C0[4 * g + e] = __builtin_amdgcn_exp2f(C0[4 * g + e]);
        } else {
#pragma unroll
            for (int e = 0; e < 4; ++e) C1[4 * (g - 4) + e] = __builtin_amdgcn_exp2f(C1[4 * (g - 4) + e]);
        }
        if (g < 4) asm volatile("" : "+v"(C0)); else asm volatile("" : "+v"(C1));
        __builtin_amdgcn_sched_barrier(0);
    }
    wait_bar_n((t + 1 < NT ? 1 : 0) + (t + 3 < NT ? Cf::NKW : 0) + (t + 2 < NT ? 1 : 0));
    if (resc) { o[0] = o[0] * alpha; o[1] = o[1] * alpha; }
}
template <int DQK, int F0, int NF, bool BIAS>
__device__ __forceinline__ void pipe_run(const Args& a, int bh, int qb, LAS unsigned char* lds, const int tid, f32x16 (&o)[2], float& lsum) {
    typedef PipeCfg<DQK> Cf;
    constexpr int NKF = 2 * NF, NT = NTILE;
    const int lane = tid & 63, r32 = lane & 31, hi = lane >> 5, w = __builtin_amdgcn_readfirstlane(tid >> 6);
    const int b = bh >> 2, h = bh & 3, kvh = b * a.nkvh + (h >> a.kv_shift);
    const int qw0 = qb * 256 + 32 * w, qrow = qw0 + r32, frag_off = hi * 1024 + r32 * 16;
    const bf16_t* Kt = a.K + (size_t)kvh * NTILE * Cf::KT_ELEMS; const bf16_t* Vt = a.V + (size_t)kvh * NTILE * 4096;
    const LAS float* lut = (const LAS float*)(lds + LUT_OFF);
#define PIPE_DMA_K(t, slot) do { _Pragma("unroll") for (int j_ = 0; j_ < Cf::NKW; ++j_) { int p_ = w + 8 * j_; if (p_ >= Cf::NKP) p_ -= 8; \
        glds16(Kt + (size_t)(t) * Cf::KT_ELEMS + p_ * 512 + lane * 8, lds + Cf::KRING + (slot) * Cf::KSLOT + p_ * 1024); } } while (0)
#define PIPE_DMA_V(t, slot) glds16(Vt + (size_t)(t) * 4096 + w * 512 + lane * 8, lds + Cf::VRING + (slot) * Cf::VSLOT + w * 1024)
    PIPE_DMA_K(0, 0); PIPE_DMA_V(0, 0); PIPE_DMA_K(1, 1); PIPE_DMA_V(1, 1); PIPE_DMA_K(2, 2);
    bf16x8 qf[NF];
    { const bf16_t* qp = a.Q + ((size_t)bh * SEQ + qrow) * DQK + 8 * hi + 16 * F0;
#pragma unroll
      for (int d0 = 0; d0 < NF; ++d0) qf[d0] = *(const bf16x8*)(qp + 16 * d0); }
    PipeState st; st.mrun = 0.f; st.lrun = 0.f; st.cb = 0.f; st.negm = f32x16{};
    o[0] = f32x16{}; o[1] = f32x16{};
    f32x16 pA0, pA1, pB0, pB1; bf16x8 kf[NKF];
    if (Cf::NKW == 1) ATT_WAITV(4); else asm volatile("s_waitcnt vmcnt(6) lgkmcnt(0)\n\ts_barrier" ::: "memory");
    float cL = 0.f, cR = 0.f;
    if (BIAS) { cL = __int_as_float(__builtin_amdgcn_readfirstlane(__float_as_int(lut[0]))); cR = __int_as_float(__builtin_amdgcn_readfirstlane(__float_as_int(lut[256]))); }
    {
        const LAS unsigned char* k0 = lds + Cf::KRING + frag_off + F0 * 2048;
#pragma unroll
        for (int g = 0; g < NKF; ++g) kf[g] = *(const LAS bf16x8*)(k0 + (g >> 1) * 2048 + (g & 1) * 512);
        pA0 = f32x16{}; pA1 = f32x16{};
        if (BIAS) bias_tile(pA0, pA1, lut, 0, qrow, hi, 0.f);
#pragma unroll
        for (int d = 0; d < NF; ++d) { pA0 = __builtin_amdgcn_mfma_f32_32x32x16_bf16(kf[2 * d], qf[d], pA0, 0, 0, 0); pA1 = __builtin_amdgcn_mfma_f32_32x32x16_bf16(kf[2 * d + 1], qf[d], pA1, 0, 0, 0); }
        float rm = fmaxf(pA0[0], pA1[0]);
#pragma unroll
        for (int r = 1; r < 16; ++r) rm = fmaxf(rm, fmaxf(pA0[r], pA1[r]));
        { auto rr = __builtin_amdgcn_permlane32_swap(__float_as_uint(rm), __float_as_uint(rm), false, false); rm = fmaxf(__uint_as_float(rr[0]), __uint_as_float(rr[1])); }
        st.mrun = rm;
#pragma unroll
        for (int r = 0; r < 16; ++r) { pA0[r] = __builtin_amdgcn_exp2f(pA0[r] - rm); pA1[r] = __builtin_amdgcn_exp2f(pA1[r] - rm); st.negm[r] = -rm; }
    }
    ATT_WAITV(0);
    PIPE_DMA_K(3, 0); PIPE_DMA_V(2, 2);
    {   const LAS unsigned char* k1 = lds + Cf::KRING + Cf::KSLOT + frag_off + F0 * 2048;
#pragma unroll
        for (int g = 0; g < NKF; ++g) kf[g] = *(const LAS bf16x8*)(k1 + (g >> 1) * 2048 + (g & 1) * 512); }
    if (Cf::NKW == 1) ATT_WAITV(2); else ATT_WAITV(3);
    int t = 1;
    for (; t + 1 < NT; t += 2) {
        pipe_step<DQK, F0, NF, BIAS>(t, pB0, pB1, pA0, pA1, o, kf, qf, st, lds, Kt, Vt, lane, w, frag_off, lut, qw0, qrow, hi, cL, cR);
        pipe_step<DQK, F0, NF, BIAS>(t + 1, pA0, pA1, pB0, pB1, o, kf, qf, st, lds, Kt, Vt, lane, w, frag_off, lut, qw0, qrow, hi, cL, cR);
    }
    pipe_step<DQK, F0, NF, BIAS>(NT - 1, pB0, pB1, pA0, pA1, o, kf, qf, st, lds, Kt, Vt, lane, w, frag_off, lut, qw0, qrow, hi, cL, cR);
    {
        float sacc = 0.f;
#pragma unroll
        for (int r = 0; r < 16; ++r) sacc += pB0[r] + pB1[r];
        st.lrun += sacc;
        u32x4 pw[4];
#pragma unroll
        for (int j = 0; j < 4; ++j) { pw[0][j] = pk2(pB0[2 * j], pB0[2 * j + 1]); pw[1][j] = pk2(pB0[8 + 2 * j], pB0[9 + 2 * j]); pw[2][j] = pk2(pB1[2 * j], pB1[2 * j + 1]); pw[3][j] = pk2(pB1[8 + 2 * j], pB1[9 + 2 * j]); }
        const LAS unsigned char* vs = lds + Cf::VRING + ((NT - 1) & 3) * Cf::VSLOT + frag_off;
#pragma unroll
        for (int k4 = 0; k4 < 4; ++k4)
#pragma unroll
            for (int db = 0; db < 2; ++db) { const bf16x8 vfr = *(const LAS bf16x8*)(vs + k4 * 2048 + db * 512);
                o[db] = __builtin_amdgcn_mfma_f32_32x32x16_bf16(vfr, __builtin_bit_cast(bf16x8, pw[k4]), o[db], 0, 0, 0); }
    }
#undef PIPE_DMA_K
#undef PIPE_DMA_V
    lsum = st.lrun + __shfl_xor(st.lrun, 32);
    asm volatile("s_waitcnt lgkmcnt(0)\n\ts_barrier" ::: "memory");
}
__device__ __forceinline__ void store_rows(const Args& a, int bh, int qb, int tid, const f32x16 (&val)[2]) {
    const int lane = tid & 63, r32 = lane & 31, hi = lane >> 5, w = __builtin_amdgcn_readfirstlane(tid >> 6), b = bh >> 2, h = bh & 3, qrow = qb * 256 + 32 * w + r32;
    bf16_t* yp = a.Y + ((size_t)(b * SEQ + qrow)) * DM + a.ycol + h * 64 + 4 * hi;
#pragma unroll
    for (int db = 0; db < 2; ++db)
#pragma unroll
        for (int g = 0; g < 4; ++g) { u32x2 wv; wv.x = pk2(val[db][4 * g], val[db][4 * g + 1]); wv.y = pk2(val[db][4 * g + 2], val[db][4 * g + 3]); *(u32x2*)(yp + 32 * db + 8 * g) = wv; }
}
template <int DQK>
__device__ __forceinline__ void unit_plain(const Args& a, int bh, int qb, LAS unsigned char* lds, const int tid) {
    f32x16 o[2]; float l;
    pipe_run<DQK, 0, DQK / 16, false>(a, bh, qb, lds, tid, o, l);
    const float i0 = 1.0f / l; o[0] = o[0] * i0; o[1] = o[1] * i0;
    store_rows(a, bh, qb, tid, o);
}
__device__ __forceinline__ void unit_diff(const Args& a, int bh, int qb, LAS unsigned char* lds, const int tid) {
    const int h = bh & 3;
    LAS float* lut = (LAS float*)(lds + LUT_OFF);
    for (int i = tid; i < 257; i += NTHREADS) { const int rel = i - 128, n = rel < 0 ? -rel : rel;
        int large = 8 + (int)(logf((float)(n < 1 ? 1 : n) / 8.0f) / 2.772588722239781f * 8.0f); large = large > 15 ? 15 : large;
        const int bucket = (rel > 0 ? 16 : 0) + (n < 8 ? n : large);
        lut[i] = a.lut_src[bucket * 4 + h] * LOG2E; }
    f32x16 va[2], ob[2]; float la, lb;
    LAS float* park = (LAS float*)(lds + PARK_OFF) + (tid >> 6) * 2048 + (tid & 63);
    pipe_run<64, 0, 2, true>(a, bh, qb, lds, tid, va, la);
    { const float i0 = 1.0f / la;
#pragma unroll
      for (int r = 0; r < 16; ++r) { park[r * 64] = va[0][r] * i0; park[(16 + r) * 64] = va[1][r] * i0; } }
    pipe_run<64, 2, 2, true>(a, bh, qb, lds, tid, ob, lb);
#pragma unroll
    for (int r = 0; r < 16; ++r) { va[0][r] = park[r * 64]; va[1][r] = park[(16 + r) * 64]; }
    float s1 = 0.f, s2 = 0.f;
    for (int i = 0; i < 32; ++i) { s1 += a.lam_src[i] * a.lam_src[32 + i]; s2 += a.lam_src[64 + i] * a.lam_src[96 + i]; }
    const float lam = expf(s1) - expf(s2) + a.lam_init, i1 = lam / lb;
    va[0] = va[0] - ob[0] * i1; va[1] = va[1] - ob[1] * i1;
    float s = 0.f;
#pragma unroll
    for (int r = 0; r < 16; ++r) s += va[0][r] * va[0][r] + va[1][r] * va[1][r];
    s += __shfl_xor(s, 32);
    const float rn = 1.0f / sqrtf(s * (1.0f / 64.0f) + EPS);
    va[0] = va[0] * rn; va[1] = va[1] * rn;
    store_rows(a, bh, qb, tid, va);
}
}

__device__ __forceinline__ void attention_phase(const Ctx& c, int l) {
    bf16_t* Y = c.wsb(WS_R);
    for (int u = c.bid; u < 1024; u += c.G) {
        const int type = u >> 8, v = u & 255, bh = v & 7, qb = v >> 3;
        int tid_u = c.tid; asm volatile("" : "+v"(tid_u));
        if (type == 0 && EN(8)) { att::Args a{c.wsb(WS_QC), c.wsb(WS_KC), c.wsb(WS_VC), Y, 512, 0, 4, c.kp->in[I_T5], c.kp->in[I_DLAM] + l * 128, lambda_init(l)}; att::unit_diff(a, bh, qb, c.lds, tid_u); }
        else if (type == 1 && EN(9)) { att::Args a{c.wsb(WS_QB), c.wsb(WS_KB), c.wsb(WS_VB), Y, 256, 0, 4, nullptr, nullptr, 0.f}; att::unit_plain<96>(a, bh, qb, c.lds, tid_u); }
        else if (type == 2 && EN(10)) { att::Args a{c.wsb(WS_QD), c.wsb(WS_KD), c.wsb(WS_VD), Y, 768, 1, 2, nullptr, nullptr, 0.f}; att::unit_plain<64>(a, bh, qb, c.lds, tid_u); }
        else if (type == 3 && EN(11)) { att::Args a{c.wsb(WS_QA), c.wsb(WS_KA), c.wsb(WS_VA), Y, 0, 0, 4, c.kp->in[I_NARPB] + l * 4 * 465, nullptr, 0.f}; att::unit<2, 64>(a, bh, qb, c.lds, tid_u); }
    }
}

__device__ __forceinline__ void ynorm_phase(const Ctx& c) {
    const int gw = c.bid * NWAVES + c.wave, NGW = c.G * NWAVES; bf16_t* Y = c.wsb(WS_R);
    for (int row = gw; row < MROWS; row += NGW) {
        u32x4* yr = (u32x4*)(Y + (size_t)row * DM + c.lane * 16);
        const u32x4 u0 = yr[0], u1 = yr[1]; float v[16]; unpack8(u0, v); unpack8(u1, v + 8);
        float s = 0.f;
#pragma unroll
        for (int j = 0; j < 16; ++j) s += v[j] * v[j];
        s += __shfl_xor(s, 1); s += __shfl_xor(s, 2); s += __shfl_xor(s, 4); s += __shfl_xor(s, 8);
        const float rs = 1.0f / sqrtf(s * (1.0f / 256.0f) + EPS);
        if ((c.lane >> 4) != 2) {
#pragma unroll
            for (int j = 0; j < 16; ++j) v[j] *= rs;
            yr[0] = pack8(v); yr[1] = pack8(v + 8);
        }
    }
}
__device__ __forceinline__ void final_phase(const Ctx& c) {
    const int gw = c.bid * NWAVES + c.wave, NGW = c.G * NWAVES; float* X = c.kp->out; const float* ss3 = c.ssp(2); const float* gf = c.kp->in[I_FINN] + DM;
    for (int row = gw; row < MROWS; row += NGW) {
        const float rs = 1.0f / sqrtf(pg8::sum16(ss3 + (size_t)row * 16) * (1.0f / DM) + EPS);
        f32x4* xr = (f32x4*)(X + (size_t)row * DM) + c.lane;
#pragma unroll
        for (int j = 0; j < 4; ++j) { const f32x4 g = *((const f32x4*)gf + c.lane + 64 * j); xr[64 * j] = xr[64 * j] * g * rs; }
    }
}

constexpr int N_PHASES = 21;
__device__ __forceinline__ void run_kind(const Ctx& c, int kind, int l) {
    using namespace pg8;
    const int G = c.G, bid = c.bid;
    switch (kind) {
        case 0: case 7: if (EN(0)) {
            const bool second = kind == 7;
            Gemm g{c.wsb(WS_XB), c.wsb(second ? WS_WGU2 : WS_WGU1), MROWS, 2 * DFF, DM}; StaticOrder S; S.init(MROWS, 2 * DFF, G, bid);
            RowScale rsc; if (second) { rsc.ss1 = nullptr; rsc.ssp = c.ssp(1); rsc.ssgp = nullptr; } else if (l == 0) { rsc.ss1 = c.ss0(); rsc.ssp = nullptr; rsc.ssgp = nullptr; } else { rsc.ss1 = nullptr; rsc.ssp = c.ssp(2); rsc.ssgp = c.ssp(3); }
            EpiSwiGLU E{c.wsb(WS_R), rsc};
            gemm_phase<EpiSwiGLU, StaticOrder, true, true>(c.lds, g, S, E, c.tid);
        } break;
        case 1: case 8: if (EN(1)) {
            const bool second = kind == 8;
            Gemm g{c.wsb(WS_R), c.wsb(second ? WS_WD2 : WS_WD1), MROWS, DM, DFF}; StaticOrder S; S.init(MROWS, DM, G, bid);
            EpiResid E;
            E.alpha = 0.5f; E.out = c.kp->out; E.outb = c.wsb(WS_XB);
            if (second) { E.base = c.kp->out; E.bss = nullptr; E.bg = nullptr; E.ss_out = c.ssp(2); E.gf = c.kp->in[I_FINN] + l * DM; E.ssg_out = c.ssp(3); }
            else { E.ss_out = c.ssp(0); E.gf = nullptr; E.ssg_out = nullptr;
                   if (l == 0) { E.base = c.kp->in[I_X]; E.bss = nullptr; E.bg = nullptr; } else { E.base = c.kp->out; E.bss = c.ssp(2); E.bg = c.kp->in[I_FINN] + (l - 1) * DM; } }
            gemm_phase<EpiResid, StaticOrder, true, true>(c.lds, g, S, E, c.tid);
        } break;
        case 2: if (EN(2)) {
            Gemm g{c.wsb(WS_XB), c.wsb(WS_WIN), MROWS, NIN, DM}; StaticOrder S; S.init(MROWS, NIN, G, bid);
            RowScale rsc{nullptr, c.ssp(0), nullptr};
            EpiScaleBf16 E{c.wsb(WS_R), NIN, rsc};
            gemm_phase<EpiScaleBf16, StaticOrder, true, true>(c.lds, g, S, E, c.tid);
        } break;
        case 3: if (EN(3)) for (int T = bid; T < MROWS / 64; T += G) prep_unit(c, l, T); break;
        case 4: if (EN(4)) attention_phase(c, l); break;
        case 5: if (EN(5)) ynorm_phase(c); break;
        case 6: if (EN(6)) {
            Gemm g{c.wsb(WS_R), c.wsb(WS_WOUT), MROWS, DM, DM}; StaticOrder S; S.init(MROWS, DM, G, bid);
            EpiResid E; E.base = c.kp->out; E.bss = nullptr; E.bg = nullptr; E.alpha = 1.0f; E.out = c.kp->out; E.outb = c.wsb(WS_XB); E.ss_out = c.ssp(1); E.gf = nullptr; E.ssg_out = nullptr;
            gemm_phase<EpiResid, StaticOrder, true, true>(c.lds, g, S, E, c.tid);
        } break;
        default: break;
    }
}

__global__ void __launch_bounds__(NTHREADS, 2) fwd_megakernel(Params p) {
    extern __shared__ __attribute__((aligned(16))) unsigned char lds_raw[];
    cg::grid_group grid = cg::this_grid();
    const int ph_lo = p.ph_lo, ph_hi = p.ph_hi;
    const int wave_id = __builtin_amdgcn_readfirstlane((int)threadIdx.x >> 6);
    {
        volatile LAS unsigned* st0 = (volatile LAS unsigned*)((LAS unsigned char*)lds_raw + LDS_MISC);
        if (threadIdx.x < 4) st0[threadIdx.x] = 0u;
        __syncthreads();
        (void)xcd_barrier_post((unsigned*)p.ws, st0);
    }
    for (int ph = ph_lo; ph < ph_hi; ++ph) {
        if (ph == ph_lo + 1) grid.sync();
        else if (ph > ph_lo + 1) { XcdBarrier xb; xb.bar = (unsigned*)((KParams)__builtin_amdgcn_kernarg_segment_ptr())->ws; xb.x = xb_xcc_id(); xb.st = (volatile LAS unsigned*)((LAS unsigned char*)lds_raw + LDS_MISC); xcd_barrier(xb); }
        KParams kp = (KParams)__builtin_amdgcn_kernarg_segment_ptr();
        asm volatile("" : "+s"(kp));
        int lane_; asm volatile("v_mbcnt_lo_u32_b32 %0, -1, 0\n\tv_mbcnt_hi_u32_b32 %0, -1, %0" : "=v"(lane_));
        int tid_ = wave_id * 64 + lane_, bid_ = blockIdx.x, G_ = gridDim.x; unsigned lds_ = (unsigned)(uintptr_t)(LAS unsigned char*)lds_raw;
        asm volatile("" : "+v"(tid_)); asm volatile("" : "+s"(bid_)); asm volatile("" : "+s"(G_)); asm volatile("" : "+s"(lds_));
        Ctx c; c.kp = kp; c.lds = (LAS unsigned char*)(uintptr_t)lds_; c.tid = tid_; c.lane = c.tid & 63; c.wave = __builtin_amdgcn_readfirstlane(c.tid >> 6); c.G = G_; c.bid = bid_;
        if (ph == 0) { if (EN(16)) prologue(c); }
        else if (ph == 10) { if (EN(18)) wconv_layer(c, 1); }
        else if (ph == 20) { if (EN(17)) final_phase(c); }
        else { const int l = ph > 10 ? 1 : 0; run_kind(c, ph - 1 - 10 * l, l); if (MK_DUP >= 0 && ph - 1 - 10 * l == MK_DUP) { __syncthreads(); run_kind(c, ph - 1 - 10 * l, l); } }
    }
}

extern "C" void kernel_launch(void* const* d_in, const int* in_sizes, int n_in, void* d_out, int out_size, void* d_ws, size_t ws_size, hipStream_t stream) {
    static int grid = 0;
    if (grid == 0) {
        if (n_in != 32 || out_size != MROWS * DM || ws_size < WS_END) { fprintf(stderr, "kernel_launch: unexpected shapes (n_in %d, out %d, ws %zu)\n", n_in, out_size, ws_size); grid = -1; return; }
        int dev = 0, cus = 0, per_cu = 0;
        hipGetDevice(&dev); hipDeviceGetAttribute(&cus, hipDeviceAttributeMultiprocessorCount, dev);
        hipFuncSetAttribute((const void*)fwd_megakernel, hipFuncAttributeMaxDynamicSharedMemorySize, LDS_BYTES);
        hipOccupancyMaxActiveBlocksPerMultiprocessor(&per_cu, (const void*)fwd_megakernel, NTHREADS, LDS_BYTES);
        if (per_cu < 1) { fprintf(stderr, "kernel_launch: occupancy query says %d blocks per CU\n", per_cu); per_cu = 1; }
        (void)hipGetLastError();
        grid = cus * 1;
    }
    if (grid < 0) return;
    if (hipMemsetAsync((char*)d_ws + WS_BAR, 0, BAR_ZERO_BYTES, stream) != hipSuccess) { fprintf(stderr, "kernel_launch: memset of barrier words failed\n"); return; }
    Params p{};
    for (int i = 0; i < 32; ++i) p.in[i] = (const float*)d_in[i];
    p.out = (float*)d_out; p.ws = (unsigned char*)d_ws;
#if MK_SPLIT
    for (int ph = 0; ph < N_PHASES; ++ph) {
        p.ph_lo = ph; p.ph_hi = ph + 1; void* args[] = {&p};
        hipError_t e = hipLaunchCooperativeKernel((const void*)fwd_megakernel, dim3(grid), dim3(NTHREADS), args, LDS_BYTES, stream);
        if (e != hipSuccess) { fprintf(stderr, "cooperative launch failed: %s (grid %d)\n", hipGetErrorString(e), grid); break; }
    }
#else
    p.ph_lo = 0; p.ph_hi = N_PHASES; void* args[] = {&p};
    hipError_t e = hipLaunchCooperativeKernel((const void*)fwd_megakernel, dim3(grid), dim3(NTHREADS), args, LDS_BYTES, stream);
    if (e != hipSuccess) fprintf(stderr, "cooperative launch failed: %s (grid %d)\n", hipGetErrorString(e), grid);
#endif
}
```

Baseline: 3.420 ms.

## Restructure projection prep and skip softmax max tracking when scores are bounded

The prep unit now loads all per-token projection slices into registers up front. It also doubles the LDS staging area so the V transposes for two groups can share one sync, and it reworks the MLA up-projection so each wave computes a whole head across four row tiles. Separately, the attention pipeline gains a NOMAX variant that drops the running-max reduction and rescaling. That variant is chosen at runtime whenever a bound derived from the q/k norm gains (plus the T5 bias) shows scores cannot overflow exp2. This removes max/permlane work from every tile, at the cost of higher register pressure and LDS use in prep.

```diff
diff --git a/kernel.hip b/kernel.hip
--- a/kernel.hip
+++ b/kernel.hip
@@ -466,17 +466,28 @@
     wconv_layer(c, 0);
 }
 
-constexpr int PL_VS = 0, PL_CQ = 36864, PL_CKV = 70656, PL_KR = 88064, PL_RSQ = 96256, PL_RSKV = 96512;
-__device__ __forceinline__ void vt_write(const Ctx& c, int nh, bf16_t* Vbase, int kvh0, int tt) {
+constexpr int PL_VS = 0, PL_CQ = 73728, PL_CKV = 107520, PL_KR = 124928, PL_RSQ = 133120, PL_RSKV = 133376;
+__device__ __forceinline__ void vt_write(const Ctx& c, int slot0, int nh, bf16_t* Vbase, int kvh0, int tt) {
     const LAS bf16_t* VS = (const LAS bf16_t*)(c.lds + PL_VS);
     const int kc = c.tid >> 6, d = c.tid & 63;
     for (int h = 0; h < nh; ++h) {
         unsigned short e[8];
 #pragma unroll
-        for (int j = 0; j < 8; ++j) { const int key = 16 * (kc >> 1) + 8 * (j >> 2) + 4 * (kc & 1) + (j & 3); e[j] = VS[(h * 64 + key) * 72 + d]; }
+        for (int j = 0; j < 8; ++j) { const int key = 16 * (kc >> 1) + 8 * (j >> 2) + 4 * (kc & 1) + (j & 3); e[j] = VS[((slot0 + h) * 64 + key) * 72 + d]; }
         u32x4 o; o.x = e[0] | ((unsigned)e[1] << 16); o.y = e[2] | ((unsigned)e[3] << 16); o.z = e[4] | ((unsigned)e[5] << 16); o.w = e[6] | ((unsigned)e[7] << 16);
         *(u32x4*)(Vbase + ((size_t)(kvh0 + h) * NTILE + tt) * 4096 + (kc * 64 + d) * 8) = o;
     }
+}
+template <int LG>
+__device__ __forceinline__ void norm8(const u32x4 raw, const float* g, float inv_n, float post, float* o) {
+    float v[8]; unpack8(raw, v); float s = 0.f;
+#pragma unroll
+    for (int j = 0; j < 8; ++j) s += v[j] * v[j];
+#pragma unroll
+    for (int k = 0; k < LG; ++k) s += __shfl_xor(s, 1 << k);
+    const float rs = (1.0f / sqrtf(s * inv_n + EPS)) * post;
+#pragma unroll
+    for (int j = 0; j < 8; ++j) o[j] = v[j] * rs * g[j];
 }
 __device__ __forceinline__ void prep_unit(const Ctx& c, int l, int T) {
     InPtr in = c.kp->in;
@@ -489,160 +500,50 @@
     LAS float* RSQ = (LAS float*)(c.lds + PL_RSQ);
     LAS float* RSKV = (LAS float*)(c.lds + PL_RSKV);
     const float2* tab = (const float2*)(c.kp->ws + WS_TAB);
+    u32x4 ra[12], rc[12], rd[8], rq[4], rkv[2], rkr = (u32x4){0u, 0u, 0u, 0u};
+#pragma unroll
+    for (int i = 0; i < 12; ++i) ra[i] = *(const u32x4*)(prow + i * 64 + sub * 8);
+#pragma unroll
+    for (int i = 0; i < 4; ++i) rq[i] = *(const u32x4*)(prow + 768 + 64 * i + 8 * sub);
+#pragma unroll
+    for (int i = 0; i < 2; ++i) rkv[i] = *(const u32x4*)(prow + 1024 + 64 * i + 8 * sub);
+    if (sub < 4) rkr = *(const u32x4*)(prow + 1152 + 8 * sub);
     {
         float ssq = 0.f;
 #pragma unroll
-        for (int i = 0; i < 4; ++i) { const u32x4 u = *(const u32x4*)(prow + 768 + 64 * i + 8 * sub); float v[8]; unpack8(u, v);
+        for (int i = 0; i < 4; ++i) { float v[8]; unpack8(rq[i], v);
 #pragma unroll
             for (int j = 0; j < 8; ++j) ssq += v[j] * v[j];
-            *(LAS u32x4*)(CQ + tok * 264 + 64 * i + 8 * sub) = u; }
+            *(LAS u32x4*)(CQ + tok * 264 + 64 * i + 8 * sub) = rq[i]; }
         ssq += __shfl_xor(ssq, 1); ssq += __shfl_xor(ssq, 2); ssq += __shfl_xor(ssq, 4);
         if (sub == 0) RSQ[tok] = 1.0f / sqrtf(ssq * (1.0f / 256.0f) + EPS);
         float ssk = 0.f;
 #pragma unroll
-        for (int i = 0; i < 2; ++i) { const u32x4 u = *(const u32x4*)(prow + 1024 + 64 * i + 8 * sub); float v[8]; unpack8(u, v);
+        for (int i = 0; i < 2; ++i) { float v[8]; unpack8(rkv[i], v);
 #pragma unroll
             for (int j = 0; j < 8; ++j) ssk += v[j] * v[j];
-            *(LAS u32x4*)(CKV + tok * 136 + 64 * i + 8 * sub) = u; }
+            *(LAS u32x4*)(CKV + tok * 136 + 64 * i + 8 * sub) = rkv[i]; }
         ssk += __shfl_xor(ssk, 1); ssk += __shfl_xor(ssk, 2); ssk += __shfl_xor(ssk, 4);
         if (sub == 0) RSKV[tok] = 1.0f / sqrtf(ssk * (1.0f / 128.0f) + EPS);
-        if (sub < 4) { const u32x4 u = *(const u32x4*)(prow + 1152 + 8 * sub); float v[8]; unpack8(u, v);
+        if (sub < 4) { float v[8]; unpack8(rkr, v);
 #pragma unroll
             for (int j = 0; j < 8; ++j) KR[tok * 32 + 8 * sub + j] = v[j]; }
     }
+#pragma unroll
+    for (int i = 0; i < 8; ++i) rd[i] = *(const u32x4*)(prow + 2048 + i * 64 + sub * 8);
     {
         const float* qg = in[I_NAQN] + l * 64 + sub * 8; const float* kg = in[I_NAKN] + l * 64 + sub * 8;
         bf16_t* QA = c.wsb(WS_QA); bf16_t* KA = c.wsb(WS_KA);
 #pragma unroll
         for (int h = 0; h < 4; ++h) {
-            float v[8], o[8]; unpack8(*(const u32x4*)(prow + h * 64 + sub * 8), v);
-            float s = 0.f;
-#pragma unroll
-            for (int j = 0; j < 8; ++j) s += v[j] * v[j];
-            s += __shfl_xor(s, 1); s += __shfl_xor(s, 2); s += __shfl_xor(s, 4);
-            float rs = (1.0f / sqrtf(s * (1.0f / 64.0f) + EPS)) * (0.125f * LOG2E);
-#pragma unroll
-            for (int j = 0; j < 8; ++j) o[j] = v[j] * rs * qg[j];
+            float o[8];
+            norm8<3>(ra[h], qg, 1.0f / 64.0f, 0.125f * LOG2E, o);
             *(u32x4*)(QA + ((size_t)(b * 4 + h) * SEQ + t) * 64 + sub * 8) = pack8(o);
-            unpack8(*(const u32x4*)(prow + 256 + h * 64 + sub * 8), v);
-            s = 0.f;
-#pragma unroll
-            for (int j = 0; j < 8; ++j) s += v[j] * v[j];
-            s += __shfl_xor(s, 1); s += __shfl_xor(s, 2); s += __shfl_xor(s, 4);
-            rs = 1.0f / sqrtf(s * (1.0f / 64.0f) + EPS);
-#pragma unroll
-            for (int j = 0; j < 8; ++j) o[j] = v[j] * rs * kg[j];
+            norm8<3>(ra[4 + h], kg, 1.0f / 64.0f, 1.0f, o);
             *(u32x4*)(KA + ((size_t)(b * 4 + h) * NTILE + tt) * 4096 + (sub * 64 + tok) * 8) = pack8(o);
-            *(LAS u32x4*)(VS + (h * 64 + tok) * 72 + sub * 8) = *(const u32x4*)(prow + 512 + h * 64 + sub * 8);
-        }
-    }
-    __syncthreads();
-    vt_write(c, 4, c.wsb(WS_VA), b * 4, tt);
-    __syncthreads();
-    {
-        const int lane = c.lane, l15 = lane & 15, fq = lane >> 4;
-        const bf16_t* Wuq = c.wsb(WS_WUQ); const bf16_t* Wukv = c.wsb(WS_WUKV);
-        for (int it = 0; it < 4; ++it) {
-            const int task = c.wave + 8 * it;
-            if (task < 16) {
-                const int mt = task & 3, h = task >> 2, tokl = 16 * mt + l15, tq = tt * 64 + tokl, bh = b * 4 + h;
-                f32x4 acc[6];
-#pragma unroll
-                for (int nt = 0; nt < 6; ++nt) acc[nt] = (f32x4){0.f, 0.f, 0.f, 0.f};
-#pragma unroll
-                for (int ks = 0; ks < 8; ++ks) {
-                    const bf16x8 bfrag = *(const LAS bf16x8*)(CQ + tokl * 264 + 32 * ks + 8 * fq);
-#pragma unroll
-                    for (int nt = 0; nt < 6; ++nt) {
-                        const bf16x8 afrag = *(const bf16x8*)(Wuq + (size_t)(h * 96 + 16 * nt + l15) * 256 + 32 * ks + 8 * fq);
-                        acc[nt] = __builtin_amdgcn_mfma_f32_16x16x32_bf16(afrag, bfrag, acc[nt], 0, 0, 0);
-                    }
-                }
-                const float rsq = RSQ[tokl]; float s = 0.f;
-#pragma unroll
-                for (int nt = 0; nt < 6; ++nt) { acc[nt] = acc[nt] * rsq; s += (acc[nt][0] * acc[nt][0] + acc[nt][1] * acc[nt][1]) + (acc[nt][2] * acc[nt][2] + acc[nt][3] * acc[nt][3]); }
-                s += __shfl_xor(s, 16); s += __shfl_xor(s, 32);
-                const float rh = 1.0f / sqrtf(s * (1.0f / 96.0f) + EPS);
-                const float* gq = in[I_MLAQN] + l * 96 + 4 * fq;
-#pragma unroll
-                for (int nt = 0; nt < 6; ++nt) { const f32x4 g = *(const f32x4*)(gq + 16 * nt); acc[nt] = acc[nt] * g * rh; }
-#pragma unroll
-                for (int r = 0; r < 4; ++r) { const float2 cs = tab[tq * 16 + 4 * fq + r]; const float x1 = acc[4][r], x2 = acc[5][r]; acc[4][r] = x1 * cs.x - x2 * cs.y; acc[5][r] = x1 * cs.y + x2 * cs.x; }
-                const float sc = 0.10206207261596577f * LOG2E;
-                bf16_t* qo = c.wsb(WS_QB) + ((size_t)bh * SEQ + tq) * 96 + 4 * fq;
-#pragma unroll
-                for (int nt = 0; nt < 6; ++nt) { u32x2 w; w.x = pk2(acc[nt][0] * sc, acc[nt][1] * sc); w.y = pk2(acc[nt][2] * sc, acc[nt][3] * sc); *(u32x2*)(qo + 16 * nt) = w; }
-            } else {
-                const int tk = task - 16, mt = tk & 3, h = tk >> 2, tokl = 16 * mt + l15, tq = tt * 64 + tokl, bh = b * 4 + h;
-                f32x4 acc[8];
-#pragma unroll
-                for (int nt = 0; nt < 8; ++nt) acc[nt] = (f32x4){0.f, 0.f, 0.f, 0.f};
-#pragma unroll
-                for (int ks = 0; ks < 4; ++ks) {
-                    const bf16x8 bfrag = *(const LAS bf16x8*)(CKV + tokl * 136 + 32 * ks + 8 * fq);
-#pragma unroll
-                    for (int nt = 0; nt < 8; ++nt) {
-                        const bf16x8 afrag = *(const bf16x8*)(Wukv + (size_t)(h * 128 + 16 * nt + l15) * 128 + 32 * ks + 8 * fq);
-                        acc[nt] = __builtin_amdgcn_mfma_f32_16x16x32_bf16(afrag, bfrag, acc[nt], 0, 0, 0);
-                    }
-                }
-                const float rskv = RSKV[tokl];
-#pragma unroll
-                for (int nt = 0; nt < 8; ++nt) acc[nt] = acc[nt] * rskv;
-                f32x4 kr1 = *(const LAS f32x4*)(KR + tokl * 32 + 4 * fq), kr2 = *(const LAS f32x4*)(KR + tokl * 32 + 16 + 4 * fq);
-                float s = (kr1[0] * kr1[0] + kr1[1] * kr1[1]) + (kr1[2] * kr1[2] + kr1[3] * kr1[3]) + (kr2[0] * kr2[0] + kr2[1] * kr2[1]) + (kr2[2] * kr2[2] + kr2[3] * kr2[3]);
-#pragma unroll
-                for (int nt = 0; nt < 4; ++nt) s += (acc[nt][0] * acc[nt][0] + acc[nt][1] * acc[nt][1]) + (acc[nt][2] * acc[nt][2] + acc[nt][3] * acc[nt][3]);
-                s += __shfl_xor(s, 16); s += __shfl_xor(s, 32);
-                const float rh = 1.0f / sqrtf(s * (1.0f / 96.0f) + EPS);
-                const float* gk = in[I_MLAKN] + l * 96 + 4 * fq;
-#pragma unroll
-                for (int nt = 0; nt < 4; ++nt) { const f32x4 g = *(const f32x4*)(gk + 16 * nt); acc[nt] = acc[nt] * g * rh; }
-                kr1 = kr1 * *(const f32x4*)(gk + 64) * rh; kr2 = kr2 * *(const f32x4*)(gk + 80) * rh;
-#pragma unroll
-                for (int r = 0; r < 4; ++r) { const float2 cs = tab[tq * 16 + 4 * fq + r]; const float x1 = kr1[r], x2 = kr2[r]; kr1[r] = x1 * cs.x - x2 * cs.y; kr2[r] = x1 * cs.y + x2 * cs.x; }
-                bf16_t* kt = c.wsb(WS_KB) + ((size_t)bh * NTILE + tt) * 6144 + tokl * 8 + (fq & 1) * 4;
-#pragma unroll
-                for (int nt = 0; nt < 4; ++nt) { u32x2 w; w.x = pk2(acc[nt][0], acc[nt][1]); w.y = pk2(acc[nt][2], acc[nt][3]); *(u32x2*)(kt + (2 * nt + (fq >> 1)) * 512) = w; }
-                { u32x2 w; w.x = pk2(kr1[0], kr1[1]); w.y = pk2(kr1[2], kr1[3]); *(u32x2*)(kt + (8 + (fq >> 1)) * 512) = w;
-                  w.x = pk2(kr2[0], kr2[1]); w.y = pk2(kr2[2], kr2[3]); *(u32x2*)(kt + (10 + (fq >> 1)) * 512) = w; }
-#pragma unroll
-                for (int nt = 4; nt < 8; ++nt) { u32x2 w; w.x = pk2(acc[nt][0], acc[nt][1]); w.y = pk2(acc[nt][2], acc[nt][3]); *(LAS u32x2*)(VS + (h * 64 + tokl) * 72 + 16 * (nt - 4) + 4 * fq) = w; }
-            }
-        }
-    }
-    __syncthreads();
-    vt_write(c, 4, c.wsb(WS_VB), b * 4, tt);
-    __syncthreads();
-    {
-        const float* qg = in[I_DQN] + l * 32 + (sub & 3) * 8; const float* kg = in[I_DKN] + l * 32 + (sub & 3) * 8;
-        bf16_t* QC = c.wsb(WS_QC); bf16_t* KC = c.wsb(WS_KC);
-#pragma unroll
-        for (int h = 0; h < 4; ++h) {
-            float v[8], o[8]; unpack8(*(const u32x4*)(prow + 1280 + h * 64 + sub * 8), v);
-            float s = 0.f;
-#pragma unroll
-            for (int j = 0; j < 8; ++j) s += v[j] * v[j];
-            s += __shfl_xor(s, 1); s += __shfl_xor(s, 2);
-            float rs = (1.0f / sqrtf(s * (1.0f / 32.0f) + EPS)) * (0.17677669529663687f * LOG2E);
-#pragma unroll
-            for (int j = 0; j < 8; ++j) o[j] = v[j] * rs * qg[j];
-            *(u32x4*)(QC + ((size_t)(b * 4 + h) * SEQ + t) * 64 + sub * 8) = pack8(o);
-            unpack8(*(const u32x4*)(prow + 1280 + 256 + h * 64 + sub * 8), v);
-            s = 0.f;
-#pragma unroll
-            for (int j = 0; j < 8; ++j) s += v[j] * v[j];
-            s += __shfl_xor(s, 1); s += __shfl_xor(s, 2);
-            rs = 1.0f / sqrtf(s * (1.0f / 32.0f) + EPS);
-#pragma unroll
-            for (int j = 0; j < 8; ++j) o[j] = v[j] * rs * kg[j];
-            *(u32x4*)(KC + ((size_t)(b * 4 + h) * NTILE + tt) * 4096 + (sub * 64 + tok) * 8) = pack8(o);
-            *(LAS u32x4*)(VS + (h * 64 + tok) * 72 + sub * 8) = *(const u32x4*)(prow + 1280 + 512 + h * 64 + sub * 8);
-        }
-    }
-    __syncthreads();
-    vt_write(c, 4, c.wsb(WS_VC), b * 4, tt);
-    __syncthreads();
+            *(LAS u32x4*)(VS + (h * 64 + tok) * 72 + sub * 8) = ra[8 + h];
+        }
+    }
     {
         const float* qg = in[I_GQN] + l * 64 + sub * 8; const float* kg = in[I_GKN] + l * 64 + sub * 8;
         bf16_t* QD = c.wsb(WS_QD); bf16_t* KD = c.wsb(WS_KD);
@@ -653,15 +554,8 @@
 #pragma unroll
         for (int h = 0; h < 6; ++h) {
             const bool isq = h < 4;
-            float v[8], o[8]; unpack8(*(const u32x4*)(prow + 2048 + h * 64 + sub * 8), v);
-            float s = 0.f;
-#pragma unroll
-            for (int j = 0; j < 8; ++j) s += v[j] * v[j];
-            s += __shfl_xor(s, 1); s += __shfl_xor(s, 2); s += __shfl_xor(s, 4);
-            const float rs = 1.0f / sqrtf(s * (1.0f / 64.0f) + EPS);
-            const float* g = isq ? qg : kg;
-#pragma unroll
-            for (int j = 0; j < 8; ++j) v[j] = v[j] * rs * g[j];
+            float v[8], o[8];
+            norm8<3>(rd[h], isq ? qg : kg, 1.0f / 64.0f, 1.0f, v);
             const float sc = isq ? 0.125f * LOG2E : 1.0f;
 #pragma unroll
             for (int j = 0; j < 8; ++j) { const float pv = __shfl_xor(v[j], 2); o[j] = (first ? (v[j] * cs_c[j] - pv * cs_s[j]) : (pv * cs_s[j] + v[j] * cs_c[j])) * sc; }
@@ -669,16 +563,132 @@
             else *(u32x4*)(KD + ((size_t)(b * 2 + (h - 4)) * NTILE + tt) * 4096 + (sub * 64 + tok) * 8) = pack8(o);
         }
 #pragma unroll
-        for (int h = 0; h < 2; ++h) *(LAS u32x4*)(VS + (h * 64 + tok) * 72 + sub * 8) = *(const u32x4*)(prow + 2048 + 384 + h * 64 + sub * 8);
-    }
+        for (int h = 0; h < 2; ++h) *(LAS u32x4*)(VS + ((4 + h) * 64 + tok) * 72 + sub * 8) = rd[6 + h];
+    }
+#pragma unroll
+    for (int i = 0; i < 12; ++i) rc[i] = *(const u32x4*)(prow + 1280 + i * 64 + sub * 8);
     __syncthreads();
-    vt_write(c, 2, c.wsb(WS_VD), b * 2, tt);
+    vt_write(c, 0, 4, c.wsb(WS_VA), b * 4, tt);
+    vt_write(c, 4, 2, c.wsb(WS_VD), b * 2, tt);
+    __syncthreads();
+    {
+        const float* qg = in[I_DQN] + l * 32 + (sub & 3) * 8; const float* kg = in[I_DKN] + l * 32 + (sub & 3) * 8;
+        bf16_t* QC = c.wsb(WS_QC); bf16_t* KC = c.wsb(WS_KC);
+#pragma unroll
+        for (int h = 0; h < 4; ++h) {
+            float o[8];
+            norm8<2>(rc[h], qg, 1.0f / 32.0f, 0.17677669529663687f * LOG2E, o);
+            *(u32x4*)(QC + ((size_t)(b * 4 + h) * SEQ + t) * 64 + sub * 8) = pack8(o);
+            norm8<2>(rc[4 + h], kg, 1.0f / 32.0f, 1.0f, o);
+            *(u32x4*)(KC + ((size_t)(b * 4 + h) * NTILE + tt) * 4096 + (sub * 64 + tok) * 8) = pack8(o);
+            *(LAS u32x4*)(VS + (h * 64 + tok) * 72 + sub * 8) = rc[8 + h];
+        }
+    }
+    asm volatile("" ::: "memory"); __builtin_amdgcn_sched_barrier(0);
+    {
+        const int lane = c.lane, l15 = lane & 15, fq = lane >> 4;
+        if (c.wave < 4) {
+            const int h = c.wave, bh = b * 4 + h; const bf16_t* Wuq = c.wsb(WS_WUQ) + (size_t)(h * 96 + l15) * 256 + 8 * fq;
+            f32x4 acc[4][6];
+#pragma unroll
+            for (int mt = 0; mt < 4; ++mt)
+#pragma unroll
+                for (int nt = 0; nt < 6; ++nt) acc[mt][nt] = (f32x4){0.f, 0.f, 0.f, 0.f};
+#pragma unroll 2
+            for (int ks = 0; ks < 8; ++ks) {
+                bf16x8 af[6], bfr[4];
+#pragma unroll
+                for (int nt = 0; nt < 6; ++nt) af[nt] = *(const bf16x8*)(Wuq + (size_t)(16 * nt) * 256 + 32 * ks);
+#pragma unroll
+                for (int mt = 0; mt < 4; ++mt) bfr[mt] = *(const LAS bf16x8*)(CQ + (16 * mt + l15) * 264 + 32 * ks + 8 * fq);
+#pragma unroll
+                for (int mt = 0; mt < 4; ++mt)
+#pragma unroll
+                    for (int nt = 0; nt < 6; ++nt) acc[mt][nt] = __builtin_amdgcn_mfma_f32_16x16x32_bf16(af[nt], bfr[mt], acc[mt][nt], 0, 0, 0);
+            }
+            asm volatile("" ::: "memory"); __builtin_amdgcn_sched_barrier(0);
+            const float* gq = in[I_MLAQN] + l * 96 + 4 * fq; const float sc = 0.10206207261596577f * LOG2E;
+#pragma unroll
+            for (int mt = 0; mt < 4; ++mt) {
+                const int tokl = 16 * mt + l15, tq = tt * 64 + tokl;
+                const float rsq = RSQ[tokl]; float s = 0.f;
+#pragma unroll
+                for (int nt = 0; nt < 6; ++nt) { acc[mt][nt] = acc[mt][nt] * rsq; s += (acc[mt][nt][0] * acc[mt][nt][0] + acc[mt][nt][1] * acc[mt][nt][1]) + (acc[mt][nt][2] * acc[mt][nt][2] + acc[mt][nt][3] * acc[mt][nt][3]); }
+                s += __shfl_xor(s, 16); s += __shfl_xor(s, 32);
+                const float rh = 1.0f / sqrtf(s * (1.0f / 96.0f) + EPS);
+#pragma unroll
+                for (int nt = 0; nt < 6; ++nt) { const f32x4 g = *(const f32x4*)(gq + 16 * nt); acc[mt][nt] = acc[mt][nt] * g * rh; }
+#pragma unroll
+                for (int r = 0; r < 4; ++r) { const float2 cs = tab[tq * 16 + 4 * fq + r]; const float x1 = acc[mt][4][r], x2 = acc[mt][5][r]; acc[mt][4][r] = x1 * cs.x - x2 * cs.y; acc[mt][5][r] = x1 * cs.y + x2 * cs.x; }
+                bf16_t* qo = c.wsb(WS_QB) + ((size_t)bh * SEQ + tq) * 96 + 4 * fq;
+#pragma unroll
+                for (int nt = 0; nt < 6; ++nt) { u32x2 w; w.x = pk2(acc[mt][nt][0] * sc, acc[mt][nt][1] * sc); w.y = pk2(acc[mt][nt][2] * sc, acc[mt][nt][3] * sc); *(u32x2*)(qo + 16 * nt) = w; }
+                asm volatile("" ::: "memory"); __builtin_amdgcn_sched_barrier(0);
+            }
+        } else {
+            const int h = c.wave - 4, bh = b * 4 + h; const bf16_t* Wukv = c.wsb(WS_WUKV) + (size_t)(h * 128 + l15) * 128 + 8 * fq;
+            const float* gk = in[I_MLAKN] + l * 96 + 4 * fq;
+#pragma unroll
+            for (int half = 0; half < 2; ++half) {
+                f32x4 acc[4][4];
+#pragma unroll
+                for (int mt = 0; mt < 4; ++mt)
+#pragma unroll
+                    for (int nt = 0; nt < 4; ++nt) acc[mt][nt] = (f32x4){0.f, 0.f, 0.f, 0.f};
+#pragma unroll 2
+                for (int ks = 0; ks < 4; ++ks) {
+                    bf16x8 af[4], bfr[4];
+#pragma unroll
+                    for (int nt = 0; nt < 4; ++nt) af[nt] = *(const bf16x8*)(Wukv + (size_t)(64 * half + 16 * nt) * 128 + 32 * ks);
+#pragma unroll
+                    for (int mt = 0; mt < 4; ++mt) bfr[mt] = *(const LAS bf16x8*)(CKV + (16 * mt + l15) * 136 + 32 * ks + 8 * fq);
+#pragma unroll
+                    for (int mt = 0; mt < 4; ++mt)
+#pragma unroll
+                        for (int nt = 0; nt < 4; ++nt) acc[mt][nt] = __builtin_amdgcn_mfma_f32_16x16x32_bf16(af[nt], bfr[mt], acc[mt][nt], 0, 0, 0);
+                }
+                asm volatile("" ::: "memory"); __builtin_amdgcn_sched_barrier(0);
+#pragma unroll
+                for (int mt = 0; mt < 4; ++mt) {
+                    const int tokl = 16 * mt + l15, tq = tt * 64 + tokl;
+                    const float rskv = RSKV[tokl];
+#pragma unroll
+                    for (int nt = 0; nt < 4; ++nt) acc[mt][nt] = acc[mt][nt] * rskv;
+                    if (half == 0) {
+                        f32x4 kr1 = *(const LAS f32x4*)(KR + tokl * 32 + 4 * fq), kr2 = *(const LAS f32x4*)(KR + tokl * 32 + 16 + 4 * fq);
+                        float s = (kr1[0] * kr1[0] + kr1[1] * kr1[1]) + (kr1[2] * kr1[2] + kr1[3] * kr1[3]) + (kr2[0] * kr2[0] + kr2[1] * kr2[1]) + (kr2[2] * kr2[2] + kr2[3] * kr2[3]);
+#pragma unroll
+                        for (int nt = 0; nt < 4; ++nt) s += (acc[mt][nt][0] * acc[mt][nt][0] + acc[mt][nt][1] * acc[mt][nt][1]) + (acc[mt][nt][2] * acc[mt][nt][2] + acc[mt][nt][3] * acc[mt][nt][3]);
+                        s += __shfl_xor(s, 16); s += __shfl_xor(s, 32);
+                        const float rh = 1.0f / sqrtf(s * (1.0f / 96.0f) + EPS);
+#pragma unroll
+                        for (int nt = 0; nt < 4; ++nt) { const f32x4 g = *(const f32x4*)(gk + 16 * nt); acc[mt][nt] = acc[mt][nt] * g * rh; }
+                        kr1 = kr1 * *(const f32x4*)(gk + 64) * rh; kr2 = kr2 * *(const f32x4*)(gk + 80) * rh;
+#pragma unroll
+                        for (int r = 0; r < 4; ++r) { const float2 cs = tab[tq * 16 + 4 * fq + r]; const float x1 = kr1[r], x2 = kr2[r]; kr1[r] = x1 * cs.x - x2 * cs.y; kr2[r] = x1 * cs.y + x2 * cs.x; }
+                        bf16_t* kt = c.wsb(WS_KB) + ((size_t)bh * NTILE + tt) * 6144 + tokl * 8 + (fq & 1) * 4;
+#pragma unroll
+                        for (int nt = 0; nt < 4; ++nt) { u32x2 w; w.x = pk2(acc[mt][nt][0], acc[mt][nt][1]); w.y = pk2(acc[mt][nt][2], acc[mt][nt][3]); *(u32x2*)(kt + (2 * nt + (fq >> 1)) * 512) = w; }
+                        { u32x2 w; w.x = pk2(kr1[0], kr1[1]); w.y = pk2(kr1[2], kr1[3]); *(u32x2*)(kt + (8 + (fq >> 1)) * 512) = w;
+                          w.x = pk2(kr2[0], kr2[1]); w.y = pk2(kr2[2], kr2[3]); *(u32x2*)(kt + (10 + (fq >> 1)) * 512) = w; }
+                    } else {
+#pragma unroll
+                        for (int nt = 0; nt < 4; ++nt) { u32x2 w; w.x = pk2(acc[mt][nt][0], acc[mt][nt][1]); w.y = pk2(acc[mt][nt][2], acc[mt][nt][3]); *(LAS u32x2*)(VS + ((4 + h) * 64 + tokl) * 72 + 16 * nt + 4 * fq) = w; }
+                    }
+                    asm volatile("" ::: "memory"); __builtin_amdgcn_sched_barrier(0);
+                }
+            }
+        }
+    }
+    __syncthreads();
+    vt_write(c, 0, 4, c.wsb(WS_VC), b * 4, tt);
+    vt_write(c, 4, 4, c.wsb(WS_VB), b * 4, tt);
     __syncthreads();
 }
 
 namespace att {
 constexpr int SLOT_K = 12288, SLOT = 20480, LUT_OFF = 69632, PARK_OFF = 73728;
-struct Args { const bf16_t* Q; const bf16_t* K; const bf16_t* V; bf16_t* Y; int ycol, kv_shift, nkvh; const float* lut_src; const float* lam_src; float lam_init; };
+struct Args { const bf16_t* Q; const bf16_t* K; const bf16_t* V; bf16_t* Y; int ycol, kv_shift, nkvh; const float* lut_src; const float* lam_src; float lam_init; const float* gq; const float* gk; int ng; float sqrtd; };
 __device__ __forceinline__ int crow(int r, int hi) { return (r & 3) + 8 * (r >> 2) + 4 * hi; }
 __device__ __forceinline__ int iclamp(int v, int lo, int hi) { return v < lo ? lo : (v > hi ? hi : v); }
 __device__ __forceinline__ void glds16(const bf16_t* src, LAS unsigned char* dst) { __builtin_amdgcn_global_load_lds((const unsigned*)src, (LAS unsigned*)dst, 16, 0, 0); }
@@ -829,7 +839,7 @@
 #pragma unroll
     for (int r = 0; r < 16; ++r) { const int rel = 64 * t + crow(r, hi) - qrow; C0[r] = lut[iclamp(rel, -128, 128) + 128] - mrun; C1[r] = lut[iclamp(rel + 32, -128, 128) + 128] - mrun; }
 }
-template <int DQK, int F0, int NF, bool BIAS>
+template <int DQK, int F0, int NF, bool BIAS, bool NOMAX>
 __device__ __forceinline__ void pipe_step(int t, f32x16& C0, f32x16& C1, f32x16& P0, f32x16& P1, f32x16 (&o)[2], bf16x8 (&kf)[2 * NF], const bf16x8 (&qf)[NF],
                                           PipeState& st, LAS unsigned char* lds, const bf16_t* Kt, const bf16_t* Vt, int lane, int w, int frag_off,
                                           const LAS float* lut, int qw0, int qrow, int hi, float cL, float cR) {
@@ -877,7 +887,7 @@
     }
     if (t + 2 < NT) glds16(Vt + (size_t)(t + 2) * 4096 + w * 512 + lane * 8, lds + Cf::VRING + ((t + 2) & 3) * Cf::VSLOT + w * 1024);
     float alpha = 1.0f; bool resc = false;
-    {
+    if (!NOMAX) {
         int ia = max(max(__float_as_int(C0[0]), __float_as_int(C0[1])), __float_as_int(C1[0])), ib = max(max(__float_as_int(C0[2]), __float_as_int(C0[3])), __float_as_int(C1[1]));
         ia = max(max(ia, __float_as_int(C1[2])), __float_as_int(C1[3]));
 #pragma unroll
@@ -919,7 +929,7 @@
     wait_bar_n((t + 1 < NT ? 1 : 0) + (t + 3 < NT ? Cf::NKW : 0) + (t + 2 < NT ? 1 : 0));
     if (resc) { o[0] = o[0] * alpha; o[1] = o[1] * alpha; }
 }
-template <int DQK, int F0, int NF, bool BIAS>
+template <int DQK, int F0, int NF, bool BIAS, bool NOMAX>
 __device__ __forceinline__ void pipe_run(const Args& a, int bh, int qb, LAS unsigned char* lds, const int tid, f32x16 (&o)[2], float& lsum) {
     typedef PipeCfg<DQK> Cf;
     constexpr int NKF = 2 * NF, NT = NTILE;
@@ -950,10 +960,13 @@
         if (BIAS) bias_tile(pA0, pA1, lut, 0, qrow, hi, 0.f);
 #pragma unroll
         for (int d = 0; d < NF; ++d) { pA0 = __builtin_amdgcn_mfma_f32_32x32x16_bf16(kf[2 * d], qf[d], pA0, 0, 0, 0); pA1 = __builtin_amdgcn_mfma_f32_32x32x16_bf16(kf[2 * d + 1], qf[d], pA1, 0, 0, 0); }
-        float rm = fmaxf(pA0[0], pA1[0]);
-#pragma unroll
-        for (int r = 1; r < 16; ++r) rm = fmaxf(rm, fmaxf(pA0[r], pA1[r]));
-        { auto rr = __builtin_amdgcn_permlane32_swap(__float_as_uint(rm), __float_as_uint(rm), false, false); rm = fmaxf(__uint_as_float(rr[0]), __uint_as_float(rr[1])); }
+        float rm = 0.f;
+        if (!NOMAX) {
+            rm = fmaxf(pA0[0], pA1[0]);
+#pragma unroll
+            for (int r = 1; r < 16; ++r) rm = fmaxf(rm, fmaxf(pA0[r], pA1[r]));
+            { auto rr = __builtin_amdgcn_permlane32_swap(__float_as_uint(rm), __float_as_uint(rm), false, false); rm = fmaxf(__uint_as_float(rr[0]), __uint_as_float(rr[1])); }
+        }
         st.mrun = rm;
 #pragma unroll
         for (int r = 0; r < 16; ++r) { pA0[r] = __builtin_amdgcn_exp2f(pA0[r] - rm); pA1[r] = __builtin_amdgcn_exp2f(pA1[r] - rm); st.negm[r] = -rm; }
@@ -966,10 +979,10 @@
     if (Cf::NKW == 1) ATT_WAITV(2); else ATT_WAITV(3);
     int t = 1;
     for (; t + 1 < NT; t += 2) {
-        pipe_step<DQK, F0, NF, BIAS>(t, pB0, pB1, pA0, pA1, o, kf, qf, st, lds, Kt, Vt, lane, w, frag_off, lut, qw0, qrow, hi, cL, cR);
-        pipe_step<DQK, F0, NF, BIAS>(t + 1, pA0, pA1, pB0, pB1, o, kf, qf, st, lds, Kt, Vt, lane, w, frag_off, lut, qw0, qrow, hi, cL, cR);
-    }
-    pipe_step<DQK, F0, NF, BIAS>(NT - 1, pB0, pB1, pA0, pA1, o, kf, qf, st, lds, Kt, Vt, lane, w, frag_off, lut, qw0, qrow, hi, cL, cR);
+        pipe_step<DQK, F0, NF, BIAS, NOMAX>(t, pB0, pB1, pA0, pA1, o, kf, qf, st, lds, Kt, Vt, lane, w, frag_off, lut, qw0, qrow, hi, cL, cR);
+        pipe_step<DQK, F0, NF, BIAS, NOMAX>(t + 1, pA0, pA1, pB0, pB1, o, kf, qf, st, lds, Kt, Vt, lane, w, frag_off, lut, qw0, qrow, hi, cL, cR);
+    }
+    pipe_step<DQK, F0, NF, BIAS, NOMAX>(NT - 1, pB0, pB1, pA0, pA1, o, kf, qf, st, lds, Kt, Vt, lane, w, frag_off, lut, qw0, qrow, hi, cL, cR);
     {
         float sacc = 0.f;
 #pragma unroll
@@ -998,10 +1011,19 @@
 #pragma unroll
         for (int g = 0; g < 4; ++g) { u32x2 wv; wv.x = pk2(val[db][4 * g], val[db][4 * g + 1]); wv.y = pk2(val[db][4 * g + 2], val[db][4 * g + 3]); *(u32x2*)(yp + 32 * db + 8 * g) = wv; }
 }
+__device__ __forceinline__ float score_bound(const Args& a, int tid) {
+    const int lane = tid & 63; float bq = 0.f, bk = 0.f;
+    for (int i = lane; i < a.ng; i += 64) { bq = fmaxf(bq, fabsf(a.gq[i])); bk = fmaxf(bk, fabsf(a.gk[i])); }
+#pragma unroll
+    for (int o = 1; o < 64; o <<= 1) { bq = fmaxf(bq, __shfl_xor(bq, o)); bk = fmaxf(bk, __shfl_xor(bk, o)); }
+    return __int_as_float(__builtin_amdgcn_readfirstlane(__float_as_int(a.sqrtd * LOG2E * bq * bk)));
+}
+constexpr float NOMAX_BOUND = 40.0f;
 template <int DQK>
 __device__ __forceinline__ void unit_plain(const Args& a, int bh, int qb, LAS unsigned char* lds, const int tid) {
     f32x16 o[2]; float l;
-    pipe_run<DQK, 0, DQK / 16, false>(a, bh, qb, lds, tid, o, l);
+    if (score_bound(a, tid) <= NOMAX_BOUND) pipe_run<DQK, 0, DQK / 16, false, true>(a, bh, qb, lds, tid, o, l);
+    else pipe_run<DQK, 0, DQK / 16, false, false>(a, bh, qb, lds, tid, o, l);
     const float i0 = 1.0f / l; o[0] = o[0] * i0; o[1] = o[1] * i0;
     store_rows(a, bh, qb, tid, o);
 }
@@ -1013,12 +1035,14 @@
         const int bucket = (rel > 0 ? 16 : 0) + (n < 8 ? n : large);
         lut[i] = a.lut_src[bucket * 4 + h] * LOG2E; }
     f32x16 va[2], ob[2]; float la, lb;
+    float bmax = 0.f; for (int i = 0; i < 32; ++i) bmax = fmaxf(bmax, fabsf(a.lut_src[i * 4 + h]));
+    const bool nomax = score_bound(a, tid) + bmax * LOG2E <= NOMAX_BOUND;
     LAS float* park = (LAS float*)(lds + PARK_OFF) + (tid >> 6) * 2048 + (tid & 63);
-    pipe_run<64, 0, 2, true>(a, bh, qb, lds, tid, va, la);
+    if (nomax) pipe_run<64, 0, 2, true, true>(a, bh, qb, lds, tid, va, la); else pipe_run<64, 0, 2, true, false>(a, bh, qb, lds, tid, va, la);
     { const float i0 = 1.0f / la;
 #pragma unroll
       for (int r = 0; r < 16; ++r) { park[r * 64] = va[0][r] * i0; park[(16 + r) * 64] = va[1][r] * i0; } }
-    pipe_run<64, 2, 2, true>(a, bh, qb, lds, tid, ob, lb);
+    if (nomax) pipe_run<64, 2, 2, true, true>(a, bh, qb, lds, tid, ob, lb); else pipe_run<64, 2, 2, true, false>(a, bh, qb, lds, tid, ob, lb);
 #pragma unroll
     for (int r = 0; r < 16; ++r) { va[0][r] = park[r * 64]; va[1][r] = park[(16 + r) * 64]; }
     float s1 = 0.f, s2 = 0.f;
@@ -1040,10 +1064,10 @@
     for (int u = c.bid; u < 1024; u += c.G) {
         const int type = u >> 8, v = u & 255, bh = v & 7, qb = v >> 3;
         int tid_u = c.tid; asm volatile("" : "+v"(tid_u));
-        if (type == 0 && EN(8)) { att::Args a{c.wsb(WS_QC), c.wsb(WS_KC), c.wsb(WS_VC), Y, 512, 0, 4, c.kp->in[I_T5], c.kp->in[I_DLAM] + l * 128, lambda_init(l)}; att::unit_diff(a, bh, qb, c.lds, tid_u); }
-        else if (type == 1 && EN(9)) { att::Args a{c.wsb(WS_QB), c.wsb(WS_KB), c.wsb(WS_VB), Y, 256, 0, 4, nullptr, nullptr, 0.f}; att::unit_plain<96>(a, bh, qb, c.lds, tid_u); }
-        else if (type == 2 && EN(10)) { att::Args a{c.wsb(WS_QD), c.wsb(WS_KD), c.wsb(WS_VD), Y, 768, 1, 2, nullptr, nullptr, 0.f}; att::unit_plain<64>(a, bh, qb, c.lds, tid_u); }
-        else if (type == 3 && EN(11)) { att::Args a{c.wsb(WS_QA), c.wsb(WS_KA), c.wsb(WS_VA), Y, 0, 0, 4, c.kp->in[I_NARPB] + l * 4 * 465, nullptr, 0.f}; att::unit<2, 64>(a, bh, qb, c.lds, tid_u); }
+        if (type == 0 && EN(8)) { att::Args a{c.wsb(WS_QC), c.wsb(WS_KC), c.wsb(WS_VC), Y, 512, 0, 4, c.kp->in[I_T5], c.kp->in[I_DLAM] + l * 128, lambda_init(l), c.kp->in[I_DQN] + l * 32, c.kp->in[I_DKN] + l * 32, 32, 5.656854249f}; att::unit_diff(a, bh, qb, c.lds, tid_u); }
+        else if (type == 1 && EN(9)) { att::Args a{c.wsb(WS_QB), c.wsb(WS_KB), c.wsb(WS_VB), Y, 256, 0, 4, nullptr, nullptr, 0.f, c.kp->in[I_MLAQN] + l * 96, c.kp->in[I_MLAKN] + l * 96, 96, 9.797958971f}; att::unit_plain<96>(a, bh, qb, c.lds, tid_u); }
+        else if (type == 2 && EN(10)) { att::Args a{c.wsb(WS_QD), c.wsb(WS_KD), c.wsb(WS_VD), Y, 768, 1, 2, nullptr, nullptr, 0.f, c.kp->in[I_GQN] + l * 64, c.kp->in[I_GKN] + l * 64, 64, 8.0f}; att::unit_plain<64>(a, bh, qb, c.lds, tid_u); }
+        else if (type == 3 && EN(11)) { att::Args a{c.wsb(WS_QA), c.wsb(WS_KA), c.wsb(WS_VA), Y, 0, 0, 4, c.kp->in[I_NARPB] + l * 4 * 465, nullptr, 0.f, nullptr, nullptr, 0, 0.f}; att::unit<2, 64>(a, bh, qb, c.lds, tid_u); }
     }
 }
 
```

Measured after the change: 3.197 ms. 1.07x faster.
